# Kernel tuning notes

Hardware: AMD Instinct MI355X
Metric: run time of the kernel (lower is better)

## Reference

```python
"""Hybrid parallel-head-group block for a flow-matching / diffusion generator over latent tokens.

One trunk layer (DEPTH of them) followed by a final RMSNorm. Each layer:
  adaLN: (shift1, scale1, gate1, shift2, scale2, gate2) = SiLU(c) @ W_mod + b_mod (latents),
         and SiLU(c_ctx) @ W_mod + b_mod (context tokens, same weights).
  mixing sub-layer: h = RMSNorm(x) * (1 + scale1) + shift1; p = h @ W_in, whose columns are
    partitioned as [q | k | v | g] for the retention head group and [B | C | h] for the
    short-conv channel group. Retention: 8 heads, 2D rotary on latent q/k, per-head learned
    exponential decay, chunkwise-recurrent form, one scan per direction (own decay per
    direction), directions summed, per-head RMS norm, SiLU(g) output gate. Short conv:
    B * conv3(C * h), depthwise width-3 centred along grid rows. Both group outputs are
    concatenated and mapped by one W_out; x += gate1 * out.
  channel sub-layer: h = RMSNorm(x) * (1 + scale2) + shift2; [a | b] = h @ W_up;
    a = depthwise width-3 centred conv along grid columns (+bias); x += gate2 * (SiLU(a) * b) @ W_down.
  Context tokens (un-noised prefix) use the same weights, read only context tokens; latent
  retention scans start from the final context state of the same direction; convolutions
  treat context and latent as separate sequences.
Inputs: x (BATCH, SEQ, D_MODEL), c (BATCH, D_MODEL), ctx (BATCH, CTX_LEN, D_MODEL), c_ctx (D_MODEL,),
  per-layer weights stacked over DEPTH. Output: (BATCH, SEQ, D_MODEL) latent stream.
"""
import jax, jax.numpy as jnp
from jax import lax
import numpy as np

D_MODEL = 2048
BATCH = 2
SEQ = 8192
DEPTH = 1

GRID_W = 64
CTX_LEN = 256
MIX_WIDTH = D_MODEL
RET_WIDTH = MIX_WIDTH // 2
RET_HEADS = 8
RET_HEAD_DIM = RET_WIDTH // RET_HEADS
CONV_CH = MIX_WIDTH - RET_WIDTH
CONV_TAPS = 3
IN_WIDTH = 4 * RET_WIDTH + 3 * CONV_CH
D_FF = ((8 * D_MODEL // 3 + 255) // 256) * 256
CHUNK = 128
ROPE_THETA = 10000.0
EPS = 1e-6
N_MOD = 6


def rms_norm(x, gain):
    xf = x.astype(jnp.float32)
    y = xf * lax.rsqrt(jnp.mean(xf * xf, axis=-1, keepdims=True) + EPS)
    return (y * gain.astype(jnp.float32)).astype(x.dtype)


def modulate(h, shift, scale):
    return h * (1 + scale) + shift


def split_heads(t):
    b, n, _ = t.shape
    return t.reshape(b, n, RET_HEADS, RET_HEAD_DIM).transpose(0, 2, 1, 3)


def merge_heads(t):
    b, h, n, d = t.shape
    return t.transpose(0, 2, 1, 3).reshape(b, n, h * d)


def head_rms_norm(o):
    of = o.astype(jnp.float32)
    return (of * lax.rsqrt(jnp.mean(of * of, axis=-1, keepdims=True) + EPS)).astype(o.dtype)


def rope1d(x, pos):
    d = x.shape[-1]
    half = d // 2
    freqs = ROPE_THETA ** (-jnp.arange(0, d, 2, dtype=jnp.float32) / d)
    ang = pos[:, None] * freqs[None, :]
    cos = jnp.cos(ang).astype(x.dtype)
    sin = jnp.sin(ang).astype(x.dtype)
    x1, x2 = x[..., :half], x[..., half:]
    return jnp.concatenate([x1 * cos - x2 * sin, x1 * sin + x2 * cos], axis=-1)


def rope2d(x, row, col):
    half = x.shape[-1] // 2
    return jnp.concatenate([rope1d(x[..., :half], row), rope1d(x[..., half:], col)], axis=-1)


def conv3_along(x, w, axis):
    n = x.shape[axis]
    pad = [(0, 0)] * x.ndim
    pad[axis] = (1, 1)
    xp = jnp.pad(x, pad)
    taps = [lax.slice_in_dim(xp, i, i + n, axis=axis) for i in range(CONV_TAPS)]
    return taps[0] * w[0] + taps[1] * w[1] + taps[2] * w[2]


def dwconv3(x, w, rows, vertical):
    if rows is None:
        return conv3_along(x, w, 1)
    b, n, ch = x.shape
    xg = x.reshape(b, rows, GRID_W, ch)
    return conv3_along(xg, w, 1 if vertical else 2).reshape(b, n, ch)


def retention_dir(q, k, v, log_gamma, s0, strict):
    '''Chunkwise-recurrent retention in one scan direction.
    o_i = sum_{j<=i (j<i if strict)} gamma^(i-j) (q_i.k_j) v_j + gamma^(i+1) q_i S0.
    q, k (B,H,N,Dk); v (B,H,N,Dv); log_gamma (H,); s0 (B,H,Dk,Dv). Returns (o, final state).'''
    b, h, n, dk = q.shape
    dv = v.shape[-1]
    nc = n // CHUNK
    dt = q.dtype
    qc = q.reshape(b, h, nc, CHUNK, dk)
    kc = k.reshape(b, h, nc, CHUNK, dk)
    vc = v.reshape(b, h, nc, CHUNK, dv)
    idx = jnp.arange(CHUNK, dtype=jnp.float32)
    rel = idx[:, None] - idx[None, :]
    mask = (rel > 0) if strict else (rel >= 0)
    lg = log_gamma[:, None, None]
    dmat = jnp.where(mask[None], jnp.exp(lg * jnp.maximum(rel, 0.0)[None]), 0.0).astype(dt)
    scores = jnp.einsum('bhnid,bhnjd->bhnij', qc, kc) * dmat[None, :, None]
    inner = jnp.einsum('bhnij,bhnje->bhnie', scores, vc)
    k_decay = jnp.exp(log_gamma[:, None] * (CHUNK - 1.0 - idx)[None]).astype(dt)
    kv = jnp.einsum('bhnjd,hj,bhnje->nbhde', kc, k_decay, vc)
    chunk_decay = jnp.exp(log_gamma * CHUNK).astype(dt)[None, :, None, None]

    def step(s, kv_n):
        return chunk_decay * s + kv_n, s

    s_final, s_prev = lax.scan(step, s0, kv)
    q_decay = jnp.exp(log_gamma[:, None] * (idx + 1.0)[None]).astype(dt)
    cross = jnp.einsum('bhnid,nbhde->bhnie', qc, s_prev) * q_decay[None, :, None, :, None]
    return (inner + cross).reshape(b, h, n, dv), s_final


def context_final_state(k, v, log_gamma, reverse):
    l = k.shape[2]
    t = jnp.arange(l, dtype=jnp.float32)
    expo = t if reverse else (l - 1.0 - t)
    w = jnp.exp(log_gamma[:, None] * expo[None]).astype(k.dtype)
    return jnp.einsum('bhtd,ht,bhte->bhde', k, w, v)


def token_mixers(p, s0_f, s0_b, log_gf, log_gb, conv_w, w_out, rows, grid_pos):
    r, cc = RET_WIDTH, CONV_CH
    q = split_heads(p[..., 0:r])
    k = split_heads(p[..., r:2 * r])
    v = split_heads(p[..., 2 * r:3 * r])
    g = p[..., 3 * r:4 * r]
    bg = p[..., 4 * r:4 * r + cc]
    cg = p[..., 4 * r + cc:4 * r + 2 * cc]
    hv = p[..., 4 * r + 2 * cc:4 * r + 3 * cc]
    if grid_pos is not None:
        q = rope2d(q, grid_pos[0], grid_pos[1])
        k = rope2d(k, grid_pos[0], grid_pos[1])
    k = k * (RET_HEAD_DIM ** -0.5)
    o_f, s_f = retention_dir(q, k, v, log_gf, s0_f, False)
    o_b_rev, s_b = retention_dir(jnp.flip(q, 2), jnp.flip(k, 2), jnp.flip(v, 2), log_gb, s0_b, True)
    o = head_rms_norm(o_f + jnp.flip(o_b_rev, 2))
    ret = merge_heads(o) * jax.nn.silu(g)
    conv = bg * dwconv3(cg * hv, conv_w, rows, vertical=False)
    mix = jnp.concatenate([ret, conv], axis=-1) @ w_out
    return mix, s_f, s_b


def conv_ffn(h, w_up, conv_w, conv_b, w_down, rows):
    u = h @ w_up
    a, b = u[..., :D_FF], u[..., D_FF:]
    a = dwconv3(a, conv_w, rows, vertical=True) + conv_b
    return (jax.nn.silu(a) * b) @ w_down


def setup_inputs(seed: int = 0) -> dict:
    key = jax.random.key(seed)
    ks = jax.random.split(key, 20)
    f32 = jnp.float32

    def nrm(k, shape, scale):
        return jax.random.normal(k, shape, f32) * scale

    decay_logit = jnp.asarray(np.log(2.0 ** (5 + np.arange(RET_HEADS)) - 1.0).astype(np.float32))
    return {
        'x': nrm(ks[0], (BATCH, SEQ, D_MODEL), 1.0),
        'c': nrm(ks[1], (BATCH, D_MODEL), 1.0),
        'ctx': nrm(ks[2], (BATCH, CTX_LEN, D_MODEL), 1.0),
        'c_ctx': nrm(ks[3], (D_MODEL,), 1.0),
        'w_mod': nrm(ks[4], (DEPTH, D_MODEL, N_MOD * D_MODEL), D_MODEL ** -0.5),
        'b_mod': nrm(ks[5], (DEPTH, N_MOD * D_MODEL), 0.01),
        'norm1_g': 1.0 + nrm(ks[6], (DEPTH, D_MODEL), 0.02),
        'w_in': nrm(ks[7], (DEPTH, D_MODEL, IN_WIDTH), D_MODEL ** -0.5),
        'ret_decay_fwd': decay_logit[None] + nrm(ks[8], (DEPTH, RET_HEADS), 0.1),
        'ret_decay_bwd': decay_logit[None] + nrm(ks[9], (DEPTH, RET_HEADS), 0.1),
        'conv_w': nrm(ks[10], (DEPTH, CONV_TAPS, CONV_CH), CONV_TAPS ** -0.5),
        'w_out': nrm(ks[11], (DEPTH, MIX_WIDTH, D_MODEL), MIX_WIDTH ** -0.5),
        'norm2_g': 1.0 + nrm(ks[12], (DEPTH, D_MODEL), 0.02),
        'w_up': nrm(ks[13], (DEPTH, D_MODEL, 2 * D_FF), D_MODEL ** -0.5),
        'ffn_conv_w': nrm(ks[14], (DEPTH, CONV_TAPS, D_FF), CONV_TAPS ** -0.5),
        'ffn_conv_b': nrm(ks[15], (DEPTH, D_FF), 0.01),
        'w_down': nrm(ks[16], (DEPTH, D_FF, D_MODEL), D_FF ** -0.5),
        'final_g': 1.0 + nrm(ks[17], (D_MODEL,), 0.02),
    }


def reference(x, c, ctx, c_ctx, w_mod, b_mod, norm1_g, w_in, ret_decay_fwd, ret_decay_bwd,
              conv_w, w_out, norm2_g, w_up, ffn_conv_w, ffn_conv_b, w_down, final_g):
    b, n, _ = x.shape
    rows = n // GRID_W
    pos = jnp.arange(n, dtype=jnp.int32)
    grid_pos = ((pos // GRID_W).astype(jnp.float32), (pos % GRID_W).astype(jnp.float32))
    r = RET_WIDTH

    for layer in range(DEPTH):
        last = layer == DEPTH - 1
        mod = (jax.nn.silu(c) @ w_mod[layer] + b_mod[layer])[:, None, :]
        mod_c = jax.nn.silu(c_ctx) @ w_mod[layer] + b_mod[layer]
        sh1, sc1, g1, sh2, sc2, g2 = jnp.split(mod, N_MOD, axis=-1)
        csh1, csc1, cg1, csh2, csc2, cg2 = jnp.split(mod_c, N_MOD, axis=-1)
        log_gf = jax.nn.log_sigmoid(ret_decay_fwd[layer].astype(jnp.float32))
        log_gb = jax.nn.log_sigmoid(ret_decay_bwd[layer].astype(jnp.float32))

        hc = modulate(rms_norm(ctx, norm1_g[layer]), csh1, csc1)
        if last:
            pc = hc @ w_in[layer][:, r:3 * r]
            kc = split_heads(pc[..., :r]) * (RET_HEAD_DIM ** -0.5)
            vc = split_heads(pc[..., r:])
            s_f = context_final_state(kc, vc, log_gf, reverse=False)
            s_b = context_final_state(kc, vc, log_gb, reverse=True)
        else:
            zeros = jnp.zeros((b, RET_HEADS, RET_HEAD_DIM, RET_HEAD_DIM), hc.dtype)
            mix_c, s_f, s_b = token_mixers(hc @ w_in[layer], zeros, zeros, log_gf, log_gb,
                                           conv_w[layer], w_out[layer], None, None)
            ctx_mid = ctx + cg1 * mix_c
            hc2 = modulate(rms_norm(ctx_mid, norm2_g[layer]), csh2, csc2)
            ctx_next = ctx_mid + cg2 * conv_ffn(hc2, w_up[layer], ffn_conv_w[layer],
                                                ffn_conv_b[layer], w_down[layer], None)

        h = modulate(rms_norm(x, norm1_g[layer]), sh1, sc1)
        mix, _, _ = token_mixers(h @ w_in[layer], s_f, s_b, log_gf, log_gb,
                                 conv_w[layer], w_out[layer], rows, grid_pos)
        x = x + g1 * mix
        h2 = modulate(rms_norm(x, norm2_g[layer]), sh2, sc2)
        x = x + g2 * conv_ffn(h2, w_up[layer], ffn_conv_w[layer], ffn_conv_b[layer],
                              w_down[layer], rows)
        if not last:
            ctx = ctx_next

    return rms_norm(x, final_g)
```

## Files before the change

### kernel.hip

```cpp
#include <hip/hip_runtime.h>
#include <cstdio>
#include <cstdint>

#ifndef ONE_LAUNCH
#define ONE_LAUNCH 1
#endif

namespace pg8 {
#define PG8_LAS __attribute__((address_space(3)))
typedef unsigned short bf16_t;
typedef short bf16x8 __attribute__((ext_vector_type(8)));
typedef float f32x4 __attribute__((ext_vector_type(4)));
typedef unsigned u32x4 __attribute__((ext_vector_type(4)));
constexpr int BM = 256, BK = 64, HALF = 128, HTB = HALF * BK * 2, STAGE_BYTES = 8 * HTB, NXCD = 8, WGM = 8;

__host__ __device__ __forceinline__ int lds_byte(int r, int c) { const int st = (r >> 4) * 2 + (c >> 5), rr = r & 15, cc = c & 31, ob = rr * 64 + cc * 2; return st * 1024 + (ob ^ (((ob >> 9) & 1) << 5)); }
__host__ __device__ __forceinline__ void stage_rc(int b, int& R, int& C) { const int st = b / 1024, sb = b % 1024, swz = sb ^ (((sb >> 9) & 1) << 5); R = (st >> 1) * 16 + swz / 64; C = (st & 1) * 32 + (swz % 64) / 2; }
__host__ __device__ __forceinline__ int perm32(int rho) { const int n = rho >> 4, i = rho & 15; return 8 * (i >> 2) + 4 * n + (i & 3); }

struct Unit { int pm, pn; };
struct Gemm { const bf16_t* A; const bf16_t* Bt; int M, N, K; };

struct StaticOrder {
    int nM, nN, nwg, G, c;
    __host__ __device__ void init(int M, int N, int G_, int c_) { nM = M / BM; nN = N / BM; nwg = nM * nN; G = G_; c = c_; }
    __host__ __device__ bool next(int i, Unit& u) const {
        const long L = (long)i * G + c; if (L >= nwg) return false;
        int wgid = (int)L; { const int q = nwg / NXCD, r = nwg % NXCD, xcd = wgid % NXCD, off = wgid / NXCD; wgid = (xcd < r ? xcd * (q + 1) : r * (q + 1) + (xcd - r) * q) + off; }
        const int nig = WGM * nN, gid = wgid / nig, fm = gid * WGM, gsz = (nM - fm) < WGM ? (nM - fm) : WGM;
        u.pm = fm + ((wgid % nig) % gsz); u.pn = (wgid % nig) / gsz; return true;
    }
    __device__ __forceinline__ void a_ready(const Unit&) const {}
    __device__ __forceinline__ void done(const Unit&) const {}
};

__device__ __forceinline__ unsigned cvt_pk_bf16(float lo, float hi) { unsigned r; asm volatile("v_cvt_pk_bf16_f32 %0, %1, %2" : "=v"(r) : "v"(lo), "v"(hi)); return r; }


struct EpiBf16R {
    static constexpr bool PERM = true, AFTER_DRAIN = false;
    bf16_t* O; int ldc; int split_cols; size_t split_stride;
    const float* cosT; const float* sinT; int rope_hi; int sc_lo, sc_hi; float sc;
    __device__ __forceinline__ void operator()(const f32x4 (&acc)[2][2][4][2], const Unit& u, int wr, int wc, int fr, int fq) const {
        const int row0 = u.pm * BM + wr * 64 + fr; int colt = u.pn * BM; bf16_t* base = O;
        if (split_cols) { const int t = colt / split_cols; base += (size_t)t * split_stride; colt -= t * split_cols; }
        const int col0 = colt + wc * 32 + 8 * fq;
        const bool rope = u.pn < rope_hi; const float s = (u.pn >= sc_lo && u.pn < sc_hi) ? sc : 1.f;
        const int ti = 16 * (wc & 1) + 4 * fq;
#pragma unroll
        for (int ai = 0; ai < 2; ++ai)
#pragma unroll
            for (int m = 0; m < 4; ++m) {
                const int r = row0 + ai * HALF + m * 16;
                f32x4 cs = (f32x4){1.f, 1.f, 1.f, 1.f}, sn = (f32x4){0.f, 0.f, 0.f, 0.f};
                if (rope) { const int ntok = r & 8191; const int pos = (wc >> 1) ? (ntok & 63) : (ntok >> 6); cs = *(const f32x4*)(cosT + pos * 32 + ti); sn = *(const f32x4*)(sinT + pos * 32 + ti); }
                bf16_t* rowp = base + (size_t)r * ldc + col0;
#pragma unroll
                for (int bj = 0; bj < 2; ++bj) {
                    const f32x4 v0 = acc[ai][bj][m][0], v1 = acc[ai][bj][m][1]; f32x4 o0, o1;
                    o0[0] = v0[0] * cs[0] - v0[1] * sn[0]; o0[1] = v0[0] * sn[0] + v0[1] * cs[0];
                    o0[2] = v0[2] * cs[1] - v0[3] * sn[1]; o0[3] = v0[2] * sn[1] + v0[3] * cs[1];
                    o1[0] = v1[0] * cs[2] - v1[1] * sn[2]; o1[1] = v1[0] * sn[2] + v1[1] * cs[2];
                    o1[2] = v1[2] * cs[3] - v1[3] * sn[3]; o1[3] = v1[2] * sn[3] + v1[3] * cs[3];
                    o0 = o0 * s; o1 = o1 * s;
                    u32x4 w; w.x = cvt_pk_bf16(o0[0], o0[1]); w.y = cvt_pk_bf16(o0[2], o0[3]); w.z = cvt_pk_bf16(o1[0], o1[1]); w.w = cvt_pk_bf16(o1[2], o1[3]);
                    *(u32x4*)(rowp + bj * HALF) = w; }
            }
    }
};
struct EpiRes {
    static constexpr bool PERM = false, AFTER_DRAIN = false;
    const float* base; float* out; int ldc; const float* gate; int gate_bstride;
    __device__ __forceinline__ void operator()(const f32x4 (&acc)[2][2][4][2], const Unit& u, int wr, int wc, int fr, int fq) const {
        const int row0 = u.pm * BM + wr * 64 + fr, col0 = u.pn * BM + wc * 32 + 4 * fq;
        const float* gp = gate + (size_t)((u.pm * BM) >> 13) * gate_bstride + col0;
        f32x4 gv[2][2];
#pragma unroll
        for (int bj = 0; bj < 2; ++bj)
#pragma unroll
            for (int n = 0; n < 2; ++n) gv[bj][n] = *(const f32x4*)(gp + bj * HALF + n * 16);
#pragma unroll
        for (int ai = 0; ai < 2; ++ai)
#pragma unroll
            for (int m = 0; m < 4; ++m) { const size_t off = (size_t)(row0 + ai * HALF + m * 16) * ldc + col0;
#pragma unroll
                for (int bj = 0; bj < 2; ++bj)
#pragma unroll
                    for (int n = 0; n < 2; ++n) { const f32x4 bs = *(const f32x4*)(base + off + bj * HALF + n * 16); *(f32x4*)(out + off + bj * HALF + n * 16) = bs + gv[bj][n] * acc[ai][bj][m][n]; }
                if (m & 1) asm volatile("" ::: "memory"); }
    }
};

template <class Epi, class Sched, bool ALIGN_EPI = false, bool SP2 = false>
__device__ __forceinline__ void gemm_phase(PG8_LAS unsigned char* lds, const Gemm g, const Sched& S, const Epi& E) {
    const int tid = threadIdx.x, wid = __builtin_amdgcn_readfirstlane(tid >> 6), lane = tid & 63, wr = wid >> 2, wc = wid & 3, fr = lane & 15, fq = lane >> 4;
    const int K = g.K, nt = K / BK;
    unsigned voffA[2], voffB[2];
#pragma unroll
    for (int i = 0; i < 2; ++i) { int R, C; stage_rc(tid * 16 + i * 8192, R, C); const int Rb = Epi::PERM ? ((R & ~31) + perm32(R & 31)) : R;
        voffA[i] = (unsigned)(R * K + C) * 2u; voffB[i] = (unsigned)(Rb * K + C) * 2u; }
    const size_t kstep = (size_t)(BK * 2);
    const size_t hstep = (size_t)HALF * K * 2;
    const size_t tstep = 2 * hstep;
    const unsigned ldsw = (unsigned)wid * 1024u;
    const int aoff = lds_byte(wr * 64 + fr, fq * 8), boff = lds_byte(wc * 32 + fr, fq * 8);
#define PG8_SA(b, h) (((b) * 2 + (h)) * HTB)
#define PG8_SB(b, h) ((4 + (b) * 2 + (h)) * HTB)
#define PG8_STAGE(bufoff, gbase, voff) do { _Pragma("unroll") for (int _i = 0; _i < 2; ++_i) \
        __builtin_amdgcn_global_load_lds((const unsigned*)((const char*)(gbase) + (voff)[_i]), (PG8_LAS unsigned*)(lds + (bufoff) + ldsw + _i * 8192), 16, 0, 0); } while (0)
#define PG8_LDA(dst, b, h) do { _Pragma("unroll") for (int m = 0; m < 4; ++m) _Pragma("unroll") for (int k = 0; k < 2; ++k) dst[m][k] = *(const PG8_LAS bf16x8*)(lds + PG8_SA(b, h) + aoff + m * 2048 + k * 1024); } while (0)
#define PG8_LDB(dst, b, h) do { _Pragma("unroll") for (int n = 0; n < 2; ++n) _Pragma("unroll") for (int k = 0; k < 2; ++k) dst[n][k] = *(const PG8_LAS bf16x8*)(lds + PG8_SB(b, h) + boff + n * 2048 + k * 1024); } while (0)
#define PG8_MMA(ai, bj, At, Bt) do { __builtin_amdgcn_s_setprio(1); _Pragma("unroll") for (int m = 0; m < 4; ++m) _Pragma("unroll") for (int n = 0; n < 2; ++n) _Pragma("unroll") for (int k = 0; k < 2; ++k) \
        acc[ai][bj][m][n] = __builtin_amdgcn_mfma_f32_16x16x32_bf16(Bt[n][k], At[m][k], acc[ai][bj][m][n], 0, 0, 0); __builtin_amdgcn_s_setprio(0); } while (0)
#define PG8_WAIT_V(n) asm volatile("s_waitcnt vmcnt(" #n ")" ::: "memory")
#define PG8_WAIT_L(n) asm volatile("s_waitcnt lgkmcnt(" #n ")" ::: "memory")
#define PG8_BAR __builtin_amdgcn_s_barrier()
#define PG8_SCHED __builtin_amdgcn_sched_barrier(0)
    Unit cur, nxt; int ui = 0;
    if (!S.next(0, cur)) return;
    f32x4 acc[2][2][4][2];
#pragma unroll
    for (int a = 0; a < 2; ++a)
#pragma unroll
        for (int b = 0; b < 2; ++b)
#pragma unroll
            for (int m = 0; m < 4; ++m)
#pragma unroll
                for (int n = 0; n < 2; ++n) acc[a][b][m][n] = (f32x4){0.f, 0.f, 0.f, 0.f};
    bf16x8 At[4][2], B0[2][2], B1[2][2];
    const char* cA = (const char*)g.A + (size_t)cur.pm * tstep; const char* cB = (const char*)g.Bt + (size_t)cur.pn * tstep;
    S.a_ready(cur);
    if constexpr (SP2) {
        PG8_STAGE(PG8_SB(0, 0), cB, voffB); PG8_STAGE(PG8_SB(0, 1), cB + hstep, voffB); PG8_STAGE(PG8_SA(0, 0), cA, voffA); PG8_STAGE(PG8_SA(0, 1), cA + hstep, voffA);
        if (wr == 1) PG8_BAR;
        PG8_WAIT_V(2); PG8_BAR;
        PG8_STAGE(PG8_SB(1, 0), cB + kstep, voffB); PG8_STAGE(PG8_SA(1, 0), cA + kstep, voffA); PG8_STAGE(PG8_SB(1, 1), cB + hstep + kstep, voffB);
        PG8_WAIT_V(6); PG8_BAR;
    } else {
        PG8_STAGE(PG8_SB(0, 0), cB, voffB); PG8_STAGE(PG8_SA(0, 0), cA, voffA); PG8_STAGE(PG8_SB(0, 1), cB + hstep, voffB); PG8_STAGE(PG8_SA(0, 1), cA + hstep, voffA);
        if (wr == 1) PG8_BAR;
        PG8_WAIT_V(4); PG8_BAR;
        PG8_STAGE(PG8_SB(1, 0), cB + kstep, voffB); PG8_STAGE(PG8_SA(1, 0), cA + kstep, voffA); PG8_STAGE(PG8_SB(1, 1), cB + hstep + kstep, voffB);
        PG8_WAIT_V(6); PG8_BAR;
    }
    for (;;) {
        const bool has_next = S.next(ui + 1, nxt);
        const char* nA = has_next ? (const char*)g.A + (size_t)nxt.pm * tstep : cA; const char* nB = has_next ? (const char*)g.Bt + (size_t)nxt.pn * tstep : cB;
        for (int t = 0; t < nt; t += 2) {
            const bool last = (t == nt - 2);
            const char* a1 = cA + (size_t)(t + 1) * kstep;
            const char* a2 = last ? nA : cA + (size_t)(t + 2) * kstep; const char* b2 = last ? nB : cB + (size_t)(t + 2) * kstep;
            const char* a3 = a2 + kstep; const char* b3 = b2 + kstep;
            if (last && has_next) S.a_ready(nxt);
            if constexpr (SP2) {
            PG8_LDB(B0, 0, 0); PG8_LDB(B1, 0, 1); PG8_SCHED; PG8_LDA(At, 0, 0); PG8_STAGE(PG8_SA(1, 1), a1 + hstep, voffA);
            PG8_WAIT_V(8); PG8_WAIT_L(0); PG8_BAR; PG8_MMA(0, 0, At, B0); PG8_MMA(0, 1, At, B1); PG8_BAR; PG8_SCHED;
            PG8_LDA(At, 0, 1); PG8_STAGE(PG8_SB(0, 0), b2, voffB); PG8_STAGE(PG8_SB(0, 1), b2 + hstep, voffB); PG8_STAGE(PG8_SA(0, 0), a2, voffA);
            PG8_WAIT_V(8); PG8_WAIT_L(0); PG8_BAR; PG8_MMA(1, 0, At, B0); PG8_MMA(1, 1, At, B1); PG8_BAR; PG8_SCHED;
            PG8_LDB(B0, 1, 0); PG8_LDB(B1, 1, 1); PG8_SCHED; PG8_LDA(At, 1, 0); PG8_STAGE(PG8_SA(0, 1), a2 + hstep, voffA);
            PG8_WAIT_V(8); PG8_WAIT_L(0); PG8_BAR; PG8_MMA(0, 0, At, B0); PG8_MMA(0, 1, At, B1); PG8_BAR; PG8_SCHED;
            PG8_LDA(At, 1, 1); PG8_STAGE(PG8_SB(1, 0), b3, voffB); PG8_STAGE(PG8_SB(1, 1), b3 + hstep, voffB); PG8_STAGE(PG8_SA(1, 0), a3, voffA);
            PG8_WAIT_V(8); PG8_WAIT_L(0); PG8_BAR; PG8_MMA(1, 0, At, B0); PG8_MMA(1, 1, At, B1); PG8_BAR; PG8_SCHED;
            } else {
            PG8_LDB(B0, 0, 0); PG8_SCHED; PG8_LDA(At, 0, 0); PG8_STAGE(PG8_SA(1, 1), a1 + hstep, voffA);
            PG8_WAIT_L(8); PG8_BAR; PG8_WAIT_L(0); PG8_MMA(0, 0, At, B0); PG8_BAR; PG8_SCHED;
            PG8_LDB(B1, 0, 1); PG8_STAGE(PG8_SB(0, 0), b2, voffB);
            PG8_BAR; PG8_WAIT_L(0); PG8_MMA(0, 1, At, B1); PG8_BAR;
            PG8_LDA(At, 0, 1); PG8_STAGE(PG8_SA(0, 0), a2, voffA);
            PG8_BAR; PG8_WAIT_L(0); PG8_MMA(1, 0, At, B0); PG8_BAR; PG8_SCHED;
            PG8_STAGE(PG8_SB(0, 1), b2 + hstep, voffB);
            PG8_WAIT_V(6); PG8_BAR; PG8_MMA(1, 1, At, B1); PG8_BAR;
            PG8_LDB(B0, 1, 0); PG8_SCHED; PG8_LDA(At, 1, 0); PG8_STAGE(PG8_SA(0, 1), a2 + hstep, voffA);
            PG8_WAIT_L(8); PG8_BAR; PG8_WAIT_L(0); PG8_MMA(0, 0, At, B0); PG8_BAR; PG8_SCHED;
            PG8_LDB(B1, 1, 1); PG8_STAGE(PG8_SB(1, 0), b3, voffB);
            PG8_BAR; PG8_WAIT_L(0); PG8_MMA(0, 1, At, B1); PG8_BAR;
            PG8_LDA(At, 1, 1); PG8_STAGE(PG8_SA(1, 0), a3, voffA);
            PG8_BAR; PG8_WAIT_L(0); PG8_MMA(1, 0, At, B0); PG8_BAR; PG8_SCHED;
            PG8_STAGE(PG8_SB(1, 1), b3 + hstep, voffB);
            PG8_WAIT_V(6); PG8_BAR; PG8_MMA(1, 1, At, B1); PG8_BAR;
            }
        }
        if constexpr (ALIGN_EPI) { if (wr == 0) PG8_BAR; }
        if constexpr (!Epi::AFTER_DRAIN) { E(acc, cur, wr, wc, fr, fq); S.done(cur); }
        if (!has_next) break;
#pragma unroll
        for (int a = 0; a < 2; ++a)
#pragma unroll
            for (int b = 0; b < 2; ++b)
#pragma unroll
                for (int m = 0; m < 4; ++m)
#pragma unroll
                    for (int n = 0; n < 2; ++n) acc[a][b][m][n] = (f32x4){0.f, 0.f, 0.f, 0.f};
        cur = nxt; cA = nA; cB = nB; ++ui;
        if constexpr (ALIGN_EPI) { if (wr == 1) PG8_BAR; }
    }
    PG8_WAIT_V(0);
    if constexpr (!ALIGN_EPI) { if (wr == 0) PG8_BAR; }
    PG8_BAR;
#undef PG8_SA
#undef PG8_SB
#undef PG8_STAGE
#undef PG8_LDA
#undef PG8_LDB
#undef PG8_MMA
#undef PG8_WAIT_V
#undef PG8_WAIT_L
#undef PG8_BAR
#undef PG8_SCHED
}
}

constexpr int NWAVES = 8, NTHR = 512;
constexpr int BATCH = 2, SEQ = 8192, D = 2048, M = BATCH * SEQ, CTXL = 256, MC = BATCH * CTXL;
constexpr int RW = 1024, NH = 8, DH = 128, CCH = 1024, INW = 7168, DFF = 5632, NUP = 2 * DFF, NCHK = 64, CHK = 128;
constexpr int NMOD = 6 * D;
constexpr float EPS = 1e-6f;
constexpr float KSCALE = 0.08838834764831845f;
constexpr int NSL = 8;

constexpr size_t MiB = 1u << 20;
constexpr size_t WS_CTL = 0, CTL_ZERO_BYTES = 1 * MiB;
constexpr size_t WS_COS = 1 * MiB, WS_SIN = WS_COS + 16384, WS_PW = WS_COS + 32768, WS_MODF = WS_COS + 65536, WS_MODP = WS_COS + 262144;
constexpr int PWS = 260;
constexpr size_t WS_WOUT = 4 * MiB, WS_WUP = 12 * MiB, WS_WDN = 56 * MiB, WS_XN = 78 * MiB, WS_HC = 142 * MiB, WS_KVC = 144 * MiB, WS_BIG = 146 * MiB;
constexpr size_t WS_P = WS_BIG, WS_CAT = WS_BIG + 224 * MiB, WS_WIN = WS_CAT  , WS_UA = WS_BIG, WS_UB = WS_BIG + 176 * MiB;
constexpr size_t WS_END = WS_BIG + 352 * MiB;
static_assert(WS_MODP + (size_t)NSL * 3 * NMOD * 4 <= WS_WOUT, "tables");
constexpr int CW_BAR = 4096;

constexpr int LDS_BYTES = 147456;
constexpr int MISC_OFF = LDS_BYTES - 256;

#define GAS __attribute__((address_space(1)))
#define LAS __attribute__((address_space(3)))
typedef unsigned short bf16;
typedef unsigned v4u __attribute__((ext_vector_type(4)));
typedef unsigned v2u __attribute__((ext_vector_type(2)));
typedef float f32x4 __attribute__((ext_vector_type(4)));
typedef GAS unsigned gu32;
#define LDS_WAIT() asm volatile("s_waitcnt lgkmcnt(0)" ::: "memory")
#define VM_WAIT() asm volatile("s_waitcnt vmcnt(0)" ::: "memory")
__device__ __forceinline__ unsigned f2bf(float f) { unsigned u = __builtin_bit_cast(unsigned, f); return (u + 0x7fffu + ((u >> 16) & 1u)) >> 16; }
__device__ __forceinline__ unsigned pk2(float lo, float hi) { return f2bf(lo) | (f2bf(hi) << 16); }
__device__ __forceinline__ float bflo(unsigned w) { return __builtin_bit_cast(float, w << 16); }
__device__ __forceinline__ float bfhi(unsigned w) { return __builtin_bit_cast(float, w & 0xffff0000u); }
__device__ __forceinline__ float bf1(bf16 h) { return __builtin_bit_cast(float, ((unsigned)h) << 16); }
__device__ __forceinline__ float silu_f(float x) { return x / (1.f + __expf(-x)); }
__device__ __forceinline__ float wave_sum(float v) {
#pragma unroll
    for (int o = 1; o < 64; o <<= 1) v += __shfl_xor(v, o);
    return v;
}

#define XB_TMO      128
#define XB_XCNT(j)  (256  + 64 * (j))
#define XB_XSUB(j)  (1280 + 64 * (j))
#define XB_XGEN(j)  (2304 + 64 * (j))
#define XB_TOP      3328
#define XB_TOPGEN   3392
#define XCD_BAR_WORDS 3456
#define XB_SPIN_CAP (1u << 18)
__device__ __forceinline__ unsigned xb_ld(unsigned* p)              { return __hip_atomic_load(p, __ATOMIC_RELAXED, __HIP_MEMORY_SCOPE_AGENT); }
__device__ __forceinline__ unsigned xb_add(unsigned* p, unsigned v) { return __hip_atomic_fetch_add(p, v, __ATOMIC_RELAXED, __HIP_MEMORY_SCOPE_AGENT); }
__device__ __forceinline__ unsigned xb_xcc_id() { return (unsigned)__builtin_amdgcn_s_getreg((3 << 11) | 20) & 0xFu; }
#define XB_SPIN(cond, bar) do { unsigned _sp = 0; while (cond) { __builtin_amdgcn_s_sleep(1); \
    if ((++_sp & 255u) == 0u) { if (xb_ld(&(bar)[XB_TMO])) break; if (_sp > XB_SPIN_CAP) { atomicAdd(&(bar)[XB_TMO], 1u); break; } } } } while (0)
struct XcdBarrier { unsigned* bar; unsigned x; volatile LAS unsigned* st; };
__device__ __forceinline__ XcdBarrier xcd_barrier_post(unsigned* bar, volatile LAS unsigned* st) {
    XcdBarrier b; b.bar = bar; b.x = xb_xcc_id(); b.st = st;
    if (threadIdx.x == 0) (void)xb_add(&bar[XB_XCNT(b.x)], 1u);
    return b;
}
__device__ __forceinline__ void xcd_barrier_complete(unsigned* bar, unsigned x, unsigned& nloc, unsigned& nx) {
    const unsigned G = gridDim.x * gridDim.y * gridDim.z;
    unsigned sum, cnt, mine, sp = 0u;
    for (;;) {
        sum = 0u; cnt = 0u; mine = 0u;
#pragma unroll
        for (unsigned j = 0; j < 16; ++j) { const unsigned c = xb_ld(&bar[XB_XCNT(j)]); sum += c; cnt += (c > 0u) ? 1u : 0u; mine = (j == x) ? c : mine; }
        if (sum == G) break;
        __builtin_amdgcn_s_sleep(1);
        if ((++sp & 255u) == 0u) { if (xb_ld(&bar[XB_TMO])) break; if (sp > XB_SPIN_CAP) { atomicAdd(&bar[XB_TMO], 1u); break; } }
    }
    nloc = mine > 0u ? mine : 1u; nx = cnt > 0u ? cnt : 1u;
}
__device__ __forceinline__ void xcd_barrier(const XcdBarrier& b) {
    asm volatile("s_waitcnt vmcnt(0)" ::: "memory");
    __syncthreads();
    if (threadIdx.x == 0) {
        unsigned* bar = b.bar;
        __builtin_amdgcn_s_waitcnt(0);
        unsigned nloc = b.st[0], nx = b.st[1];
        if (nloc == 0u) { xcd_barrier_complete(bar, b.x, nloc, nx); b.st[0] = nloc; b.st[1] = nx; }
        const unsigned old = xb_add(&bar[XB_XSUB(b.x)], 1u);
        const unsigned gen = old / nloc;
        if (old + 1u == (gen + 1u) * nloc) {
            __builtin_amdgcn_fence(__ATOMIC_RELEASE, "agent");
            asm volatile("s_waitcnt vmcnt(0)" ::: "memory");
            const unsigned og = xb_add(&bar[XB_TOP], 1u);
            const unsigned tg = og / nx;
            if (og + 1u == (tg + 1u) * nx) xb_add(&bar[XB_TOPGEN], 1u);
            else XB_SPIN(xb_ld(&bar[XB_TOPGEN]) == tg, bar);
            __builtin_amdgcn_fence(__ATOMIC_ACQUIRE, "agent");
            xb_add(&bar[XB_XGEN(b.x)], 1u);
            asm volatile("s_waitcnt vmcnt(0)" ::: "memory");
        } else {
            XB_SPIN(xb_ld(&bar[XB_XGEN(b.x)]) == gen, bar);
            __builtin_amdgcn_fence(__ATOMIC_ACQUIRE, "agent");
            asm volatile("s_waitcnt vmcnt(0)" ::: "memory");
        }
    }
    __syncthreads();
}

struct Args { const float* in[18]; float* out; unsigned char* ws; int ph_lo, ph_hi; };
enum { IN_X = 0, IN_C, IN_CTX, IN_CCTX, IN_WMOD, IN_BMOD, IN_G1, IN_WIN, IN_DECF, IN_DECB, IN_CONVW, IN_WOUT, IN_G2, IN_WUP, IN_FCW, IN_FCB, IN_WDN, IN_GF };
enum { PH_PRO = 0, PH_NORM1, PH_GEMM_IN, PH_KV, PH_SCAN, PH_RETOUT, PH_GEMM_OUT, PH_NORM2, PH_GEMM_UP, PH_GATE, PH_GEMM_DN, PH_FNORM, NPH };

template <bool PERMQK>
__device__ __forceinline__ void p0_transpose_item(const float* W, int K, int N, bf16* WT, LAS float* scr, int item, int lane) {
    const int nblk = N / 32, kb = item / nblk, nb = item % nblk, k0 = 64 * kb, n0 = 32 * nb;
#pragma unroll 8
    for (int i = 0; i < 32; ++i) { const int kk = 2 * i + (lane >> 5); scr[kk * 33 + (lane & 31)] = W[(size_t)(k0 + kk) * N + n0 + (lane & 31)]; }
    LDS_WAIT(); asm volatile("" ::: "memory");
    const int c = lane & 7;
#pragma unroll
    for (int j = 0; j < 4; ++j) { const int n = (lane >> 3) + 8 * j; const LAS float* s = scr + (8 * c) * 33 + n;
        v4u o; o.x = pk2(s[0 * 33], s[1 * 33]); o.y = pk2(s[2 * 33], s[3 * 33]); o.z = pk2(s[4 * 33], s[5 * 33]); o.w = pk2(s[6 * 33], s[7 * 33]);
        int ng = n0 + n;
        if (PERMQK) { if (ng < 2 * RW) ng = (ng & ~63) + 2 * (ng & 31) + ((ng >> 5) & 1); }
        *(GAS v4u*)(WT + (size_t)ng * K + k0 + 8 * c) = o; }
    LDS_WAIT(); asm volatile("" ::: "memory");
}

__device__ __forceinline__ void norm_row_bf16(const float* xrow, bf16* orow, const LAS float* mulT, const LAS float* addT, int lane) {
    const GAS f32x4* xr = (const GAS f32x4*)xrow + lane;
    f32x4 v[8]; float s = 0.f;
#pragma unroll
    for (int j = 0; j < 8; ++j) { v[j] = xr[64 * j]; s += (v[j].x * v[j].x + v[j].y * v[j].y) + (v[j].z * v[j].z + v[j].w * v[j].w); }
    const float rstd = rsqrtf(wave_sum(s) * (1.f / D) + EPS);
    GAS v2u* o8 = (GAS v2u*)orow + lane;
#pragma unroll
    for (int j = 0; j < 8; ++j) { const f32x4 mu = *(const LAS f32x4*)(mulT + 4 * (lane + 64 * j)), ad = *(const LAS f32x4*)(addT + 4 * (lane + 64 * j));
        const f32x4 y = v[j] * rstd * mu + ad; v2u w; w.x = pk2(y.x, y.y); w.y = pk2(y.z, y.w); o8[64 * j] = w; }
}

__global__ void __launch_bounds__(NTHR, 2) fwd_kernel(Args args) {
    extern __shared__ __attribute__((aligned(16))) unsigned char lds_raw[];
    LAS unsigned char* lds = (LAS unsigned char*)lds_raw;
    volatile LAS unsigned* MISC = (volatile LAS unsigned*)(lds + MISC_OFF);
    const int tid = threadIdx.x, lane = tid & 63, wave = __builtin_amdgcn_readfirstlane(tid >> 6);
    const int G = gridDim.x, bx = blockIdx.x;
    const int gw = bx * NWAVES + wave, NGW = G * NWAVES;
    const int gtid = bx * NTHR + tid, NGT = G * NTHR;
    unsigned char* ws = args.ws;
    const float* x = args.in[IN_X]; float* out = args.out;
    float* COS = (float*)(ws + WS_COS); float* SIN = (float*)(ws + WS_SIN); float* PW = (float*)(ws + WS_PW);
    float* MODF = (float*)(ws + WS_MODF); float* MODP = (float*)(ws + WS_MODP);
    bf16* WIN_T = (bf16*)(ws + WS_WIN); bf16* WOUT_T = (bf16*)(ws + WS_WOUT); bf16* WUP_T = (bf16*)(ws + WS_WUP); bf16* WDN_T = (bf16*)(ws + WS_WDN);
    bf16* XN = (bf16*)(ws + WS_XN); bf16* HC = (bf16*)(ws + WS_HC); bf16* KVC = (bf16*)(ws + WS_KVC);
    bf16* P = (bf16*)(ws + WS_P); bf16* CAT = (bf16*)(ws + WS_CAT); bf16* UA = (bf16*)(ws + WS_UA); bf16* UB = (bf16*)(ws + WS_UB);
    float* KVS = out;

    if (tid < 64) MISC[tid] = 0u;
    __syncthreads();
#if ONE_LAUNCH
    XcdBarrier bar = xcd_barrier_post((unsigned*)(ws + WS_CTL) + CW_BAR, MISC + 8);
#define GRID_BAR() xcd_barrier(bar)
#else
#define GRID_BAR() do {} while (0)
#endif
    const int lo = args.ph_lo, hi = args.ph_hi;
#ifndef PHMASK
#define PHMASK 0xFFF
#endif
#define IN(k) (((PHMASK >> (k)) & 1) && lo <= (k) && (k) < hi)
#define BOTH(k) (IN(k) && IN((k) + 1))

    if (IN(PH_PRO)) {
        LAS float* scr = (LAS float*)(lds + wave * 16384);
        constexpr int I_IN = (D / 64) * (INW / 32), I_OUT = (D / 64) * (D / 32), I_UP = (D / 64) * (NUP / 32), I_DN = (DFF / 64) * (D / 32), I_GV = NSL * (NMOD / 256);
        constexpr int NIT = I_IN + I_OUT + I_UP + I_DN + I_GV;
        for (int it = gw; it < NIT; it += NGW) {
            int r = it;
            if (r < I_IN) { p0_transpose_item<true>(args.in[IN_WIN], D, INW, WIN_T, scr, r, lane); continue; } r -= I_IN;
            if (r < I_OUT) { p0_transpose_item<false>(args.in[IN_WOUT], D, D, WOUT_T, scr, r, lane); continue; } r -= I_OUT;
            if (r < I_UP) { p0_transpose_item<false>(args.in[IN_WUP], D, NUP, WUP_T, scr, r, lane); continue; } r -= I_UP;
            if (r < I_DN) { p0_transpose_item<false>(args.in[IN_WDN], DFF, D, WDN_T, scr, r, lane); continue; } r -= I_DN;
            {
                const int s = r / (NMOD / 256), cgp = r % (NMOD / 256), col = cgp * 256 + lane * 4;
                f32x4 a0 = (f32x4){0.f, 0.f, 0.f, 0.f}, a1 = a0, a2 = a0;
                for (int kb = 0; kb < 4; ++kb) {
                    const int kbase = s * 256 + kb * 64;
                    const float c0 = silu_f(args.in[IN_C][kbase + lane]), c1 = silu_f(args.in[IN_C][D + kbase + lane]), c2 = silu_f(args.in[IN_CCTX][kbase + lane]);
                    const float* wp = args.in[IN_WMOD] + (size_t)kbase * NMOD + col;
#pragma unroll 8
                    for (int kk = 0; kk < 64; ++kk) {
                        const f32x4 w = *(const f32x4*)(wp + (size_t)kk * NMOD);
                        const float b0 = __shfl(c0, kk), b1 = __shfl(c1, kk), b2 = __shfl(c2, kk);
                        a0 += w * b0; a1 += w * b1; a2 += w * b2;
                    }
                }
                *(f32x4*)(MODP + ((size_t)(s * 3 + 0)) * NMOD + col) = a0;
                *(f32x4*)(MODP + ((size_t)(s * 3 + 1)) * NMOD + col) = a1;
                *(f32x4*)(MODP + ((size_t)(s * 3 + 2)) * NMOD + col) = a2;
            }
        }
        if (gtid < 4096) { const int pos = gtid >> 5, i = gtid & 31; const float fr = powf(10000.f, -(float)i / 32.f); const float ang = (float)pos * fr; COS[gtid] = cosf(ang); SIN[gtid] = sinf(ang); }
        else if (gtid < 4096 + 2 * NH * 257) { const int idx = gtid - 4096, dir = idx / (NH * 257), h = (idx / 257) % NH, k = idx % 257;
            const float lg0 = args.in[dir ? IN_DECB : IN_DECF][h]; const float lg = fminf(lg0, 0.f) - log1pf(expf(-fabsf(lg0)));
            PW[(dir * NH + h) * PWS + k] = expf(lg * (float)k); }
        if (BOTH(PH_PRO)) GRID_BAR();
    }

    if (IN(PH_NORM1)) {
        LAS float* mulT = (LAS float*)lds;
        LAS float* addT = (LAS float*)(lds + 3 * D * 4);
        for (int i = tid; i < 3 * D; i += NTHR) { const int r = i / D, k = i % D;
            float sh = args.in[IN_BMOD][k], sc = args.in[IN_BMOD][D + k];
#pragma unroll
            for (int s = 0; s < NSL; ++s) { sh += MODP[(size_t)(s * 3 + r) * NMOD + k]; sc += MODP[(size_t)(s * 3 + r) * NMOD + D + k]; }
            mulT[i] = args.in[IN_G1][k] * (1.f + sc); addT[i] = sh; }
        for (int i = gtid; i < 3 * NMOD; i += NGT) { const int r = i / NMOD, col = i % NMOD; float a = args.in[IN_BMOD][col];
#pragma unroll
            for (int s = 0; s < NSL; ++s) a += MODP[(size_t)(s * 3 + r) * NMOD + col];
            MODF[i] = a; }
        __syncthreads();
        for (int m = gw; m < M + MC; m += NGW) {
            if (m < M) { const int b = m >> 13; norm_row_bf16(x + (size_t)m * D, XN + (size_t)m * D, mulT + b * D, addT + b * D, lane); }
            else { const int mc = m - M; norm_row_bf16(args.in[IN_CTX] + (size_t)mc * D, HC + (size_t)mc * D, mulT + 2 * D, addT + 2 * D, lane); }
        }
        if (BOTH(PH_NORM1)) GRID_BAR();
    }

    if (IN(PH_GEMM_IN)) {
        __syncthreads();
        { pg8::Gemm g{XN, WIN_T, M, INW, D}; pg8::StaticOrder S; S.init(M, INW, G, bx);
          pg8::EpiBf16R E{P, INW, 0, 0, COS, SIN, 8, 4, 8, KSCALE};
          pg8::gemm_phase<pg8::EpiBf16R, pg8::StaticOrder, true, true>(lds, g, S, E); }
        { pg8::Gemm g{HC, WIN_T + (size_t)RW * D, MC, 2 * RW, D}; pg8::StaticOrder S; S.init(MC, 2 * RW, G, bx);
          pg8::EpiBf16R E{KVC, 2 * RW, 0, 0, COS, SIN, 0, 0, 4, KSCALE};
          pg8::gemm_phase<pg8::EpiBf16R, pg8::StaticOrder, true, true>(lds, g, S, E); }
        if (BOTH(PH_GEMM_IN)) GRID_BAR();
    }

    if (IN(PH_KV)) {
        __syncthreads();
        LAS float* Kf = (LAS float*)lds;
        LAS float* Vf = (LAS float*)(lds + 65536);
        for (int item = bx; item < BATCH * NH * NCHK; item += G) {
            const int b = item >> 9, h = (item >> 6) & 7, ch = item & 63;
            const size_t tok0 = (size_t)b * SEQ + (size_t)ch * CHK;
#pragma unroll
            for (int i = 0; i < 4; ++i) { const int p = tid + NTHR * i, row = p >> 4, c16 = p & 15;
                const v4u kq = *(const GAS v4u*)(P + (tok0 + row) * INW + RW + h * DH + c16 * 8);
                const v4u vq = *(const GAS v4u*)(P + (tok0 + row) * INW + 2 * RW + h * DH + c16 * 8);
                LAS f32x4* kd = (LAS f32x4*)(Kf + row * 128 + c16 * 8); LAS f32x4* vd = (LAS f32x4*)(Vf + row * 128 + c16 * 8);
                kd[0] = (f32x4){bflo(kq.x), bfhi(kq.x), bflo(kq.y), bfhi(kq.y)}; kd[1] = (f32x4){bflo(kq.z), bfhi(kq.z), bflo(kq.w), bfhi(kq.w)};
                vd[0] = (f32x4){bflo(vq.x), bfhi(vq.x), bflo(vq.y), bfhi(vq.y)}; vd[1] = (f32x4){bflo(vq.z), bfhi(vq.z), bflo(vq.w), bfhi(vq.w)}; }
            __syncthreads();
            const int dk0 = (tid >> 4) * 4, dv0 = (tid & 15) * 8;
            float af[4][8], ab[4][8];
#pragma unroll
            for (int a = 0; a < 4; ++a)
#pragma unroll
                for (int c = 0; c < 8; ++c) { af[a][c] = 0.f; ab[a][c] = 0.f; }
            const float* pwf = PW + (0 * NH + h) * PWS; const float* pwb = PW + (1 * NH + h) * PWS;
            for (int j = 0; j < CHK; ++j) {
                const float wf = pwf[127 - j], wb = pwb[j];
                const f32x4 k4 = *(const LAS f32x4*)(Kf + j * 128 + dk0);
                const f32x4 v0 = *(const LAS f32x4*)(Vf + j * 128 + dv0), v1 = *(const LAS f32x4*)(Vf + j * 128 + dv0 + 4);
#pragma unroll
                for (int a = 0; a < 4; ++a) { const float kf = k4[a] * wf, kb = k4[a] * wb;
#pragma unroll
                    for (int c = 0; c < 4; ++c) { af[a][c] += kf * v0[c]; af[a][c + 4] += kf * v1[c]; ab[a][c] += kb * v0[c]; ab[a][c + 4] += kb * v1[c]; } }
            }
            float* of = KVS + ((((size_t)(0 * BATCH + b) * NH + h) * NCHK + ch) * DH) * DH;
            float* ob = KVS + ((((size_t)(1 * BATCH + b) * NH + h) * NCHK + ch) * DH) * DH;
#pragma unroll
            for (int a = 0; a < 4; ++a) {
                *(f32x4*)(of + (size_t)(dk0 + a) * DH + dv0) = (f32x4){af[a][0], af[a][1], af[a][2], af[a][3]}; *(f32x4*)(of + (size_t)(dk0 + a) * DH + dv0 + 4) = (f32x4){af[a][4], af[a][5], af[a][6], af[a][7]};
                *(f32x4*)(ob + (size_t)(dk0 + a) * DH + dv0) = (f32x4){ab[a][0], ab[a][1], ab[a][2], ab[a][3]}; *(f32x4*)(ob + (size_t)(dk0 + a) * DH + dv0 + 4) = (f32x4){ab[a][4], ab[a][5], ab[a][6], ab[a][7]}; }
            __syncthreads();
        }
        for (int item = bx; item < M / 64; item += G) {
            const int c8 = tid & 127, tg = tid >> 7;
            const size_t n0 = (size_t)item * 64 + tg * 16;
            const float* cw = args.in[IN_CONVW];
            float w0[8], w1[8], w2[8];
#pragma unroll
            for (int e = 0; e < 8; ++e) { w0[e] = cw[c8 * 8 + e]; w1[e] = cw[CCH + c8 * 8 + e]; w2[e] = cw[2 * CCH + c8 * 8 + e]; }
            float pv[8], cv[8], nv[8];
            auto ldch = [&](size_t n, float* o) { const v4u cq = *(const GAS v4u*)(P + n * INW + 5 * RW + c8 * 8), hq = *(const GAS v4u*)(P + n * INW + 6 * RW + c8 * 8);
                o[0] = bflo(cq.x) * bflo(hq.x); o[1] = bfhi(cq.x) * bfhi(hq.x); o[2] = bflo(cq.y) * bflo(hq.y); o[3] = bfhi(cq.y) * bfhi(hq.y);
                o[4] = bflo(cq.z) * bflo(hq.z); o[5] = bfhi(cq.z) * bfhi(hq.z); o[6] = bflo(cq.w) * bflo(hq.w); o[7] = bfhi(cq.w) * bfhi(hq.w); };
            if (tg > 0) ldch(n0 - 1, pv); else {
#pragma unroll
                for (int e = 0; e < 8; ++e) pv[e] = 0.f; }
            ldch(n0, cv);
            for (int t = 0; t < 16; ++t) {
                const size_t n = n0 + t;
                if ((n & 63) != 63) ldch(n + 1, nv); else {
#pragma unroll
                    for (int e = 0; e < 8; ++e) nv[e] = 0.f; }
                const v4u bq = *(const GAS v4u*)(P + n * INW + 4 * RW + c8 * 8);
                float bb[8] = {bflo(bq.x), bfhi(bq.x), bflo(bq.y), bfhi(bq.y), bflo(bq.z), bfhi(bq.z), bflo(bq.w), bfhi(bq.w)};
                float o[8];
#pragma unroll
                for (int e = 0; e < 8; ++e) { o[e] = bb[e] * (w0[e] * pv[e] + w1[e] * cv[e] + w2[e] * nv[e]); pv[e] = cv[e]; cv[e] = nv[e]; }
                v4u w; w.x = pk2(o[0], o[1]); w.y = pk2(o[2], o[3]); w.z = pk2(o[4], o[5]); w.w = pk2(o[6], o[7]);
                *(GAS v4u*)(CAT + n * D + RW + c8 * 8) = w;
            }
        }
        if (BOTH(PH_KV)) GRID_BAR();
    }

    if (IN(PH_SCAN)) {
        for (int e4 = gtid; e4 < 2 * BATCH * NH * DH * DH / 4; e4 += NGT) {
            const int dv4 = e4 & 31, dk = (e4 >> 5) & 127, h = (e4 >> 12) & 7, b = (e4 >> 15) & 1, dir = e4 >> 16;
            const float* pw = PW + (dir * NH + h) * PWS;
            f32x4 s = (f32x4){0.f, 0.f, 0.f, 0.f};
            for (int t = 0; t < CTXL; ++t) {
                const float w = dir ? pw[t] : pw[CTXL - 1 - t];
                const bf16* row = KVC + (size_t)(b * CTXL + t) * (2 * RW);
                const float kk = bf1(row[h * DH + dk]) * w;
                const v2u vq = *(const GAS v2u*)(row + RW + h * DH + dv4 * 4);
                s += (f32x4){bflo(vq.x), bfhi(vq.x), bflo(vq.y), bfhi(vq.y)} * kk;
            }
            const float cd = pw[CHK];
            float* base = KVS + (((size_t)(dir * BATCH + b) * NH + h) * NCHK) * DH * DH + (size_t)dk * DH + dv4 * 4;
#pragma unroll 8
            for (int i = 0; i < NCHK; ++i) {
                const int n = dir ? (NCHK - 1 - i) : i;
                f32x4* p = (f32x4*)(base + (size_t)n * DH * DH);
                const f32x4 t = *p; *p = s; s = s * cd + t;
            }
        }
        if (BOTH(PH_SCAN)) GRID_BAR();
    }

    if (IN(PH_RETOUT)) {
        __syncthreads();
        constexpr int LS = 136;
        LAS bf16* Qs = (LAS bf16*)lds; LAS bf16* Ks = Qs + 128 * LS; LAS bf16* Vs = Ks + 128 * LS; LAS bf16* Ps = Vs + 128 * LS;
        LAS float* pwl = (LAS float*)(lds + 4 * 128 * LS * 2);
        for (int item = bx; item < BATCH * NH * NCHK; item += G) {
            const int b = item >> 9, h = (item >> 6) & 7, ch = item & 63;
            const size_t tok0 = (size_t)b * SEQ + (size_t)ch * CHK;
#pragma unroll
            for (int i = 0; i < 4; ++i) { const int p = tid + NTHR * i, row = p >> 4, c16 = p & 15;
                *(LAS v4u*)(Qs + row * LS + c16 * 8) = *(const GAS v4u*)(P + (tok0 + row) * INW + h * DH + c16 * 8);
                *(LAS v4u*)(Ks + row * LS + c16 * 8) = *(const GAS v4u*)(P + (tok0 + row) * INW + RW + h * DH + c16 * 8);
                *(LAS v4u*)(Vs + row * LS + c16 * 8) = *(const GAS v4u*)(P + (tok0 + row) * INW + 2 * RW + h * DH + c16 * 8); }
            if (tid < 2 * 129) { const int dir = tid / 129, k = tid % 129; pwl[dir * 132 + k] = PW[(dir * NH + h) * PWS + k]; }
            __syncthreads();
            const int ig = tid >> 4, jl = tid & 15;
#pragma unroll 1
            for (int half = 0; half < 2; ++half) {
                float sc[4][4];
#pragma unroll
                for (int a = 0; a < 4; ++a)
#pragma unroll
                    for (int c = 0; c < 4; ++c) sc[a][c] = 0.f;
#pragma unroll 1
                for (int d8 = 0; d8 < 16; ++d8) {
                    v4u q[4], k[4];
#pragma unroll
                    for (int a = 0; a < 4; ++a) q[a] = *(const LAS v4u*)(Qs + (4 * ig + a) * LS + d8 * 8);
#pragma unroll
                    for (int c = 0; c < 4; ++c) k[c] = *(const LAS v4u*)(Ks + (jl + 16 * (4 * half + c)) * LS + d8 * 8);
#pragma unroll
                    for (int a = 0; a < 4; ++a)
#pragma unroll
                        for (int c = 0; c < 4; ++c) {
                            sc[a][c] += bflo(q[a].x) * bflo(k[c].x) + bfhi(q[a].x) * bfhi(k[c].x) + bflo(q[a].y) * bflo(k[c].y) + bfhi(q[a].y) * bfhi(k[c].y)
                                      + bflo(q[a].z) * bflo(k[c].z) + bfhi(q[a].z) * bfhi(k[c].z) + bflo(q[a].w) * bflo(k[c].w) + bfhi(q[a].w) * bfhi(k[c].w); }
                }
#pragma unroll
                for (int a = 0; a < 4; ++a)
#pragma unroll
                    for (int c = 0; c < 4; ++c) { const int i = 4 * ig + a, j = jl + 16 * (4 * half + c);
                        const float dm = (j <= i) ? pwl[i - j] : pwl[132 + (j - i)];
                        Ps[i * LS + j] = (bf16)f2bf(sc[a][c] * dm); }
            }
            __syncthreads();
            {
                const int dv0 = 8 * jl;
                float o[4][8];
#pragma unroll
                for (int a = 0; a < 4; ++a)
#pragma unroll
                    for (int c = 0; c < 8; ++c) o[a][c] = 0.f;
#pragma unroll 1
                for (int j8 = 0; j8 < 16; ++j8) {
                    v4u p[4];
#pragma unroll
                    for (int a = 0; a < 4; ++a) p[a] = *(const LAS v4u*)(Ps + (4 * ig + a) * LS + j8 * 8);
#pragma unroll
                    for (int jj = 0; jj < 8; ++jj) {
                        const v4u vq = *(const LAS v4u*)(Vs + (j8 * 8 + jj) * LS + dv0);
                        const float vv[8] = {bflo(vq.x), bfhi(vq.x), bflo(vq.y), bfhi(vq.y), bflo(vq.z), bfhi(vq.z), bflo(vq.w), bfhi(vq.w)};
#pragma unroll
                        for (int a = 0; a < 4; ++a) { const unsigned pw_ = (jj >> 1) == 0 ? p[a].x : (jj >> 1) == 1 ? p[a].y : (jj >> 1) == 2 ? p[a].z : p[a].w;
                            const float pa = (jj & 1) ? bfhi(pw_) : bflo(pw_);
#pragma unroll
                            for (int c = 0; c < 8; ++c) o[a][c] += pa * vv[c]; }
                    }
                }
                const float* Sf = KVS + ((((size_t)(0 * BATCH + b) * NH + h) * NCHK + ch) * DH) * DH;
                const float* Sb = KVS + ((((size_t)(1 * BATCH + b) * NH + h) * NCHK + ch) * DH) * DH;
                float qdf[4], qdb[4];
#pragma unroll
                for (int a = 0; a < 4; ++a) { const int i = 4 * ig + a; qdf[a] = pwl[i + 1]; qdb[a] = pwl[132 + (CHK - i)]; }
#pragma unroll 1
                for (int kp = 0; kp < 64; ++kp) {
                    unsigned qw[4];
#pragma unroll
                    for (int a = 0; a < 4; ++a) qw[a] = *(const LAS unsigned*)(Qs + (4 * ig + a) * LS + kp * 2);
#pragma unroll
                    for (int kk = 0; kk < 2; ++kk) {
                        const int dk = kp * 2 + kk;
                        const f32x4 f0 = *(const f32x4*)(Sf + (size_t)dk * DH + dv0), f1 = *(const f32x4*)(Sf + (size_t)dk * DH + dv0 + 4);
                        const f32x4 b0 = *(const f32x4*)(Sb + (size_t)dk * DH + dv0), b1 = *(const f32x4*)(Sb + (size_t)dk * DH + dv0 + 4);
#pragma unroll
                        for (int a = 0; a < 4; ++a) { const float qa = kk ? bfhi(qw[a]) : bflo(qw[a]); const float qaf = qa * qdf[a], qab = qa * qdb[a];
#pragma unroll
                            for (int c = 0; c < 4; ++c) { o[a][c] += qaf * f0[c] + qab * b0[c]; o[a][c + 4] += qaf * f1[c] + qab * b1[c]; } }
                    }
                }
#pragma unroll
                for (int a = 0; a < 4; ++a) { const int i = 4 * ig + a;
                    float ss = 0.f;
#pragma unroll
                    for (int c = 0; c < 8; ++c) ss += o[a][c] * o[a][c];
                    ss += __shfl_xor(ss, 1); ss += __shfl_xor(ss, 2); ss += __shfl_xor(ss, 4); ss += __shfl_xor(ss, 8);
                    const float rstd = rsqrtf(ss * (1.f / DH) + EPS);
                    const v4u gq = *(const GAS v4u*)(P + (tok0 + i) * INW + 3 * RW + h * DH + dv0);
                    const float gg[8] = {bflo(gq.x), bfhi(gq.x), bflo(gq.y), bfhi(gq.y), bflo(gq.z), bfhi(gq.z), bflo(gq.w), bfhi(gq.w)};
                    float r[8];
#pragma unroll
                    for (int c = 0; c < 8; ++c) r[c] = o[a][c] * rstd * silu_f(gg[c]);
                    v4u w; w.x = pk2(r[0], r[1]); w.y = pk2(r[2], r[3]); w.z = pk2(r[4], r[5]); w.w = pk2(r[6], r[7]);
                    *(GAS v4u*)(CAT + (tok0 + i) * D + h * DH + dv0) = w; }
            }
            __syncthreads();
        }
        if (BOTH(PH_RETOUT)) GRID_BAR();
    }

    if (IN(PH_GEMM_OUT)) {
        __syncthreads();
        pg8::Gemm g{CAT, WOUT_T, M, D, D}; pg8::StaticOrder S; S.init(M, D, G, bx);
        pg8::EpiRes E{x, out, D, MODF + 2 * D, NMOD};
        pg8::gemm_phase<pg8::EpiRes, pg8::StaticOrder, true, true>(lds, g, S, E);
        if (BOTH(PH_GEMM_OUT)) GRID_BAR();
    }

    if (IN(PH_NORM2)) {
        __syncthreads();
        LAS float* mulT = (LAS float*)lds; LAS float* addT = (LAS float*)(lds + 2 * D * 4);
        for (int i = tid; i < 2 * D; i += NTHR) { const int r = i / D, k = i % D;
            mulT[i] = args.in[IN_G2][k] * (1.f + MODF[(size_t)r * NMOD + 4 * D + k]); addT[i] = MODF[(size_t)r * NMOD + 3 * D + k]; }
        __syncthreads();
        for (int m = gw; m < M; m += NGW) { const int b = m >> 13; norm_row_bf16(out + (size_t)m * D, XN + (size_t)m * D, mulT + b * D, addT + b * D, lane); }
        if (BOTH(PH_NORM2)) GRID_BAR();
    }

    if (IN(PH_GEMM_UP)) {
        __syncthreads();
        pg8::Gemm g{XN, WUP_T, M, NUP, D}; pg8::StaticOrder S; S.init(M, NUP, G, bx);
        pg8::EpiBf16R E{UA, DFF, DFF, (size_t)(WS_UB - WS_UA) / 2, COS, SIN, 0, 0, 0, 1.f};
        pg8::gemm_phase<pg8::EpiBf16R, pg8::StaticOrder, true, true>(lds, g, S, E);
        if (BOTH(PH_GEMM_UP)) GRID_BAR();
    }

    if (IN(PH_GATE)) {
        const float* fw = args.in[IN_FCW]; const float* fb = args.in[IN_FCB];
        for (int idx = gtid; idx < M * (DFF / 8); idx += NGT) {
            const int n = idx / (DFF / 8), c8 = idx % (DFF / 8), grow = (n & (SEQ - 1)) >> 6;
            const size_t off = (size_t)n * DFF + c8 * 8;
            const v4u z = (v4u){0u, 0u, 0u, 0u};
            const v4u a0 = grow > 0 ? *(const GAS v4u*)(UA + off - (size_t)64 * DFF) : z;
            const v4u a1 = *(const GAS v4u*)(UA + off);
            const v4u a2 = grow < 127 ? *(const GAS v4u*)(UA + off + (size_t)64 * DFF) : z;
            const v4u bq = *(const GAS v4u*)(UB + off);
            const float A0[8] = {bflo(a0.x), bfhi(a0.x), bflo(a0.y), bfhi(a0.y), bflo(a0.z), bfhi(a0.z), bflo(a0.w), bfhi(a0.w)};
            const float A1[8] = {bflo(a1.x), bfhi(a1.x), bflo(a1.y), bfhi(a1.y), bflo(a1.z), bfhi(a1.z), bflo(a1.w), bfhi(a1.w)};
            const float A2[8] = {bflo(a2.x), bfhi(a2.x), bflo(a2.y), bfhi(a2.y), bflo(a2.z), bfhi(a2.z), bflo(a2.w), bfhi(a2.w)};
            const float BB[8] = {bflo(bq.x), bfhi(bq.x), bflo(bq.y), bfhi(bq.y), bflo(bq.z), bfhi(bq.z), bflo(bq.w), bfhi(bq.w)};
            float o[8];
#pragma unroll
            for (int e = 0; e < 8; ++e) { const int c = c8 * 8 + e; const float av = fw[c] * A0[e] + fw[DFF + c] * A1[e] + fw[2 * DFF + c] * A2[e] + fb[c]; o[e] = silu_f(av) * BB[e]; }
            v4u w; w.x = pk2(o[0], o[1]); w.y = pk2(o[2], o[3]); w.z = pk2(o[4], o[5]); w.w = pk2(o[6], o[7]);
            *(GAS v4u*)(UB + off) = w;
        }
        if (BOTH(PH_GATE)) GRID_BAR();
    }

    if (IN(PH_GEMM_DN)) {
        __syncthreads();
        pg8::Gemm g{UB, WDN_T, M, D, DFF}; pg8::StaticOrder S; S.init(M, D, G, bx);
        pg8::EpiRes E{out, out, D, MODF + 5 * D, NMOD};
        pg8::gemm_phase<pg8::EpiRes, pg8::StaticOrder, true, true>(lds, g, S, E);
        if (BOTH(PH_GEMM_DN)) GRID_BAR();
    }

    if (IN(PH_FNORM)) {
        const float* gfin = args.in[IN_GF];
        for (int m = gw; m < M; m += NGW) {
            GAS f32x4* xr = (GAS f32x4*)(out + (size_t)m * D) + lane;
            f32x4 v[8]; float s = 0.f;
#pragma unroll
            for (int j = 0; j < 8; ++j) { v[j] = xr[64 * j]; s += (v[j].x * v[j].x + v[j].y * v[j].y) + (v[j].z * v[j].z + v[j].w * v[j].w); }
            const float rstd = rsqrtf(wave_sum(s) * (1.f / D) + EPS);
#pragma unroll
            for (int j = 0; j < 8; ++j) { const f32x4 gg = *(const f32x4*)(gfin + 4 * (lane + 64 * j)); xr[64 * j] = v[j] * rstd * gg; }
        }
    }
#undef IN
#undef BOTH
}

extern "C" void kernel_launch(void* const* d_in, const int* in_sizes, int n_in, void* d_out, int out_size, void* d_ws, size_t ws_size, hipStream_t stream) {
    static int grid = 0;
    if (grid == 0) {
        if (n_in != 18 || in_sizes[0] != M * D || out_size != M * D || ws_size < WS_END) { fprintf(stderr, "kernel_launch: unexpected shapes/workspace (n_in %d, in0 %d, out %d, ws %zu, need %zu); nothing launched\n", n_in, n_in > 0 ? in_sizes[0] : -1, out_size, ws_size, (size_t)WS_END); grid = -1; return; }
        int dev = 0, cus = 0, per_cu = 0;
        if (hipGetDevice(&dev) != hipSuccess || hipDeviceGetAttribute(&cus, hipDeviceAttributeMultiprocessorCount, dev) != hipSuccess) { grid = -1; return; }
        if (hipFuncSetAttribute((const void*)fwd_kernel, hipFuncAttributeMaxDynamicSharedMemorySize, LDS_BYTES) != hipSuccess) { fprintf(stderr, "kernel_launch: hipFuncSetAttribute failed\n"); grid = -1; return; }
        if (hipOccupancyMaxActiveBlocksPerMultiprocessor(&per_cu, (const void*)fwd_kernel, NTHR, LDS_BYTES) != hipSuccess || per_cu < 1) { fprintf(stderr, "kernel_launch: occupancy query says %d\n", per_cu); per_cu = 1; }
        (void)hipGetLastError();
        grid = cus * (per_cu < 1 ? 1 : 1);
    }
    if (grid < 0) return;
    (void)hipMemsetAsync((char*)d_ws + WS_CTL, 0, CTL_ZERO_BYTES, stream);
    Args a{};
    for (int i = 0; i < 18; ++i) a.in[i] = (const float*)d_in[i];
    a.out = (float*)d_out; a.ws = (unsigned char*)d_ws;
#if ONE_LAUNCH
    a.ph_lo = 0; a.ph_hi = NPH;
    void* kargs[] = {&a};
    hipError_t e = hipLaunchCooperativeKernel((const void*)fwd_kernel, dim3(grid), dim3(NTHR), kargs, LDS_BYTES, stream);
    if (e != hipSuccess) fprintf(stderr, "kernel_launch: cooperative launch failed: %s (grid %d)\n", hipGetErrorString(e), grid);
#else
    for (int p = 0; p < NPH; ++p) { a.ph_lo = p; a.ph_hi = p + 1; hipLaunchKernelGGL(fwd_kernel, dim3(grid), dim3(NTHR), LDS_BYTES, stream, a); }
#endif
}
```

Before: 2.597 ms.

## Move retention chunk-state and intra-chunk attention onto MFMA with bf16 prefix states

The per-chunk KV state build and the retention output (QK^T, PV and the inter-chunk state contribution) now use bf16 MFMA tiles read from swizzled LDS with transposed reads, replacing scalar FMA loops. Decay weights are folded into V before the outer product. The context final state is built chunkwise by the same MFMA path, so the scan no longer loops over all context tokens. The scan writes bf16 prefix states into a separate buffer for the output phase to read. A REP_MASK profiling knob is also added; it is off by default. Storing states in bf16 lowers precision and uses more workspace.

```diff
diff --git a/kernel.hip b/kernel.hip
--- a/kernel.hip
+++ b/kernel.hip
@@ -224,7 +224,9 @@
 constexpr int PWS = 260;
 constexpr size_t WS_WOUT = 4 * MiB, WS_WUP = 12 * MiB, WS_WDN = 56 * MiB, WS_XN = 78 * MiB, WS_HC = 142 * MiB, WS_KVC = 144 * MiB, WS_BIG = 146 * MiB;
 constexpr size_t WS_P = WS_BIG, WS_CAT = WS_BIG + 224 * MiB, WS_WIN = WS_CAT  , WS_UA = WS_BIG, WS_UB = WS_BIG + 176 * MiB;
-constexpr size_t WS_END = WS_BIG + 352 * MiB;
+constexpr size_t WS_SPV = WS_BIG + 288 * MiB;
+constexpr size_t WS_CTXS = WS_BIG + 352 * MiB;
+constexpr size_t WS_END = WS_CTXS + 4 * MiB;
 static_assert(WS_MODP + (size_t)NSL * 3 * NMOD * 4 <= WS_WOUT, "tables");
 constexpr int CW_BAR = 4096;
 
@@ -251,6 +253,20 @@
     for (int o = 1; o < 64; o <<= 1) v += __shfl_xor(v, o);
     return v;
 }
+
+
+typedef short s16x4 __attribute__((ext_vector_type(4)));
+typedef short bf16x8 __attribute__((ext_vector_type(8)));
+__device__ __forceinline__ unsigned off_b(unsigned row, unsigned ch) { return 256u * row + 16u * (ch ^ (((row & 3u) << 2) | ((row >> 2) & 3u))); }
+__device__ __forceinline__ s16x4 tr_rd(LAS unsigned char* p) { return __builtin_bit_cast(s16x4, __builtin_amdgcn_ds_read_tr16_b64_v4i16((LAS s16x4*)p)); }
+__device__ __forceinline__ bf16x8 tr_frag(LAS unsigned char* img, unsigned lane, unsigned Ra, unsigned Rb, unsigned c) {
+    const unsigned q = (lane & 15u) >> 2, p = lane & 3u;
+    const s16x4 lo = tr_rd(img + off_b(Ra + q, 2u * c + (p >> 1)) + 8u * (p & 1u));
+    const s16x4 hi = tr_rd(img + off_b(Rb + q, 2u * c + (p >> 1)) + 8u * (p & 1u));
+    return __builtin_shufflevector(lo, hi, 0, 1, 2, 3, 4, 5, 6, 7);
+}
+__device__ __forceinline__ bf16x8 row_frag(LAS unsigned char* img, unsigned lane, unsigned rb, unsigned s_) { return *(const LAS bf16x8*)(img + off_b(16u * rb + (lane & 15u), 4u * s_ + (lane >> 4))); }
+__device__ __forceinline__ v4u scale_pk8(v4u q, float w) { v4u o; o.x = pk2(bflo(q.x) * w, bfhi(q.x) * w); o.y = pk2(bflo(q.y) * w, bfhi(q.y) * w); o.z = pk2(bflo(q.z) * w, bfhi(q.z) * w); o.w = pk2(bflo(q.w) * w, bfhi(q.w) * w); return o; }
 
 #define XB_TMO      128
 #define XB_XCNT(j)  (256  + 64 * (j))
@@ -360,6 +376,7 @@
     bf16* WIN_T = (bf16*)(ws + WS_WIN); bf16* WOUT_T = (bf16*)(ws + WS_WOUT); bf16* WUP_T = (bf16*)(ws + WS_WUP); bf16* WDN_T = (bf16*)(ws + WS_WDN);
     bf16* XN = (bf16*)(ws + WS_XN); bf16* HC = (bf16*)(ws + WS_HC); bf16* KVC = (bf16*)(ws + WS_KVC);
     bf16* P = (bf16*)(ws + WS_P); bf16* CAT = (bf16*)(ws + WS_CAT); bf16* UA = (bf16*)(ws + WS_UA); bf16* UB = (bf16*)(ws + WS_UB);
+    float* CTXS = (float*)(ws + WS_CTXS); bf16* SPV = (bf16*)(ws + WS_SPV);
     float* KVS = out;
 
     if (tid < 64) MISC[tid] = 0u;
@@ -376,8 +393,13 @@
 #endif
 #define IN(k) (((PHMASK >> (k)) & 1) && lo <= (k) && (k) < hi)
 #define BOTH(k) (IN(k) && IN((k) + 1))
+#ifndef REP_MASK
+#define REP_MASK 0
+#endif
+#define REPS(k) ((((REP_MASK) >> (k)) & 1) + 1)
 
     if (IN(PH_PRO)) {
+      for (int rep_ = 0; rep_ < REPS(PH_PRO); ++rep_) {
         LAS float* scr = (LAS float*)(lds + wave * 16384);
         constexpr int I_IN = (D / 64) * (INW / 32), I_OUT = (D / 64) * (D / 32), I_UP = (D / 64) * (NUP / 32), I_DN = (DFF / 64) * (D / 32), I_GV = NSL * (NMOD / 256);
         constexpr int NIT = I_IN + I_OUT + I_UP + I_DN + I_GV;
@@ -410,10 +432,12 @@
         else if (gtid < 4096 + 2 * NH * 257) { const int idx = gtid - 4096, dir = idx / (NH * 257), h = (idx / 257) % NH, k = idx % 257;
             const float lg0 = args.in[dir ? IN_DECB : IN_DECF][h]; const float lg = fminf(lg0, 0.f) - log1pf(expf(-fabsf(lg0)));
             PW[(dir * NH + h) * PWS + k] = expf(lg * (float)k); }
+      }
         if (BOTH(PH_PRO)) GRID_BAR();
     }
 
     if (IN(PH_NORM1)) {
+      for (int rep_ = 0; rep_ < REPS(PH_NORM1); ++rep_) {
         LAS float* mulT = (LAS float*)lds;
         LAS float* addT = (LAS float*)(lds + 3 * D * 4);
         for (int i = tid; i < 3 * D; i += NTHR) { const int r = i / D, k = i % D;
@@ -430,10 +454,12 @@
             if (m < M) { const int b = m >> 13; norm_row_bf16(x + (size_t)m * D, XN + (size_t)m * D, mulT + b * D, addT + b * D, lane); }
             else { const int mc = m - M; norm_row_bf16(args.in[IN_CTX] + (size_t)mc * D, HC + (size_t)mc * D, mulT + 2 * D, addT + 2 * D, lane); }
         }
+      }
         if (BOTH(PH_NORM1)) GRID_BAR();
     }
 
     if (IN(PH_GEMM_IN)) {
+      for (int rep_ = 0; rep_ < REPS(PH_GEMM_IN); ++rep_) {
         __syncthreads();
         { pg8::Gemm g{XN, WIN_T, M, INW, D}; pg8::StaticOrder S; S.init(M, INW, G, bx);
           pg8::EpiBf16R E{P, INW, 0, 0, COS, SIN, 8, 4, 8, KSCALE};
@@ -441,46 +467,57 @@
         { pg8::Gemm g{HC, WIN_T + (size_t)RW * D, MC, 2 * RW, D}; pg8::StaticOrder S; S.init(MC, 2 * RW, G, bx);
           pg8::EpiBf16R E{KVC, 2 * RW, 0, 0, COS, SIN, 0, 0, 4, KSCALE};
           pg8::gemm_phase<pg8::EpiBf16R, pg8::StaticOrder, true, true>(lds, g, S, E); }
+      }
         if (BOTH(PH_GEMM_IN)) GRID_BAR();
     }
 
     if (IN(PH_KV)) {
-        __syncthreads();
-        LAS float* Kf = (LAS float*)lds;
-        LAS float* Vf = (LAS float*)(lds + 65536);
-        for (int item = bx; item < BATCH * NH * NCHK; item += G) {
-            const int b = item >> 9, h = (item >> 6) & 7, ch = item & 63;
-            const size_t tok0 = (size_t)b * SEQ + (size_t)ch * CHK;
+      for (int rep_ = 0; rep_ < REPS(PH_KV); ++rep_) {
+        __syncthreads();
+        LAS unsigned char* Kimg = lds; LAS unsigned char* Vfimg = lds + 32768; LAS unsigned char* Vbimg = lds + 65536;
+        for (int item = bx; item < BATCH * NH * NCHK + BATCH * NH * 2; item += G) {
+            const bf16* kptr; const bf16* vptr; size_t stride; int wfo, wbo, h; float* outf; float* outb;
+            if (item < BATCH * NH * NCHK) { const int b = item >> 9, ch = item & 63; h = (item >> 6) & 7;
+                kptr = P + ((size_t)b * SEQ + (size_t)ch * CHK) * INW + RW + h * DH; vptr = kptr + RW; stride = INW; wfo = 127; wbo = 0;
+                outf = KVS + ((((size_t)(0 * BATCH + b) * NH + h) * NCHK + ch) * DH) * DH; outb = KVS + ((((size_t)(1 * BATCH + b) * NH + h) * NCHK + ch) * DH) * DH; }
+            else { const int r = item - BATCH * NH * NCHK, b = r >> 4, c = r & 1; h = (r >> 1) & 7;
+                kptr = KVC + ((size_t)b * CTXL + (size_t)c * CHK) * (2 * RW) + h * DH; vptr = kptr + RW; stride = 2 * RW; wfo = CTXL - 1 - CHK * c; wbo = CHK * c;
+                outf = CTXS + ((((size_t)(0 * BATCH + b) * NH + h) * 2 + c) * DH) * DH; outb = CTXS + ((((size_t)(1 * BATCH + b) * NH + h) * 2 + c) * DH) * DH; }
+            const float* pwf = PW + (0 * NH + h) * PWS; const float* pwb = PW + (1 * NH + h) * PWS;
 #pragma unroll
             for (int i = 0; i < 4; ++i) { const int p = tid + NTHR * i, row = p >> 4, c16 = p & 15;
-                const v4u kq = *(const GAS v4u*)(P + (tok0 + row) * INW + RW + h * DH + c16 * 8);
-                const v4u vq = *(const GAS v4u*)(P + (tok0 + row) * INW + 2 * RW + h * DH + c16 * 8);
-                LAS f32x4* kd = (LAS f32x4*)(Kf + row * 128 + c16 * 8); LAS f32x4* vd = (LAS f32x4*)(Vf + row * 128 + c16 * 8);
-                kd[0] = (f32x4){bflo(kq.x), bfhi(kq.x), bflo(kq.y), bfhi(kq.y)}; kd[1] = (f32x4){bflo(kq.z), bfhi(kq.z), bflo(kq.w), bfhi(kq.w)};
-                vd[0] = (f32x4){bflo(vq.x), bfhi(vq.x), bflo(vq.y), bfhi(vq.y)}; vd[1] = (f32x4){bflo(vq.z), bfhi(vq.z), bflo(vq.w), bfhi(vq.w)}; }
+                const v4u kq = *(const GAS v4u*)(kptr + (size_t)row * stride + c16 * 8);
+                const v4u vq = *(const GAS v4u*)(vptr + (size_t)row * stride + c16 * 8);
+                const float wf = pwf[wfo - row], wb = pwb[wbo + row];
+                const unsigned o = off_b(row, c16);
+                *(LAS v4u*)(Kimg + o) = kq; *(LAS v4u*)(Vfimg + o) = scale_pk8(vq, wf); *(LAS v4u*)(Vbimg + o) = scale_pk8(vq, wb); }
             __syncthreads();
-            const int dk0 = (tid >> 4) * 4, dv0 = (tid & 15) * 8;
-            float af[4][8], ab[4][8];
-#pragma unroll
-            for (int a = 0; a < 4; ++a)
-#pragma unroll
-                for (int c = 0; c < 8; ++c) { af[a][c] = 0.f; ab[a][c] = 0.f; }
-            const float* pwf = PW + (0 * NH + h) * PWS; const float* pwb = PW + (1 * NH + h) * PWS;
-            for (int j = 0; j < CHK; ++j) {
-                const float wf = pwf[127 - j], wb = pwb[j];
-                const f32x4 k4 = *(const LAS f32x4*)(Kf + j * 128 + dk0);
-                const f32x4 v0 = *(const LAS f32x4*)(Vf + j * 128 + dv0), v1 = *(const LAS f32x4*)(Vf + j * 128 + dv0 + 4);
-#pragma unroll
-                for (int a = 0; a < 4; ++a) { const float kf = k4[a] * wf, kb = k4[a] * wb;
-#pragma unroll
-                    for (int c = 0; c < 4; ++c) { af[a][c] += kf * v0[c]; af[a][c + 4] += kf * v1[c]; ab[a][c] += kb * v0[c]; ab[a][c + 4] += kb * v1[c]; } }
-            }
-            float* of = KVS + ((((size_t)(0 * BATCH + b) * NH + h) * NCHK + ch) * DH) * DH;
-            float* ob = KVS + ((((size_t)(1 * BATCH + b) * NH + h) * NCHK + ch) * DH) * DH;
-#pragma unroll
-            for (int a = 0; a < 4; ++a) {
-                *(f32x4*)(of + (size_t)(dk0 + a) * DH + dv0) = (f32x4){af[a][0], af[a][1], af[a][2], af[a][3]}; *(f32x4*)(of + (size_t)(dk0 + a) * DH + dv0 + 4) = (f32x4){af[a][4], af[a][5], af[a][6], af[a][7]};
-                *(f32x4*)(ob + (size_t)(dk0 + a) * DH + dv0) = (f32x4){ab[a][0], ab[a][1], ab[a][2], ab[a][3]}; *(f32x4*)(ob + (size_t)(dk0 + a) * DH + dv0 + 4) = (f32x4){ab[a][4], ab[a][5], ab[a][6], ab[a][7]}; }
+            {
+                const unsigned g4 = lane >> 4, fr = lane & 15; const int dkg = wave >> 1, dvh = wave & 1;
+                f32x4 accf[4][2], accb[4][2];
+#pragma unroll
+                for (int mt = 0; mt < 4; ++mt)
+#pragma unroll
+                    for (int nt = 0; nt < 2; ++nt) { accf[mt][nt] = (f32x4){0.f, 0.f, 0.f, 0.f}; accb[mt][nt] = (f32x4){0.f, 0.f, 0.f, 0.f}; }
+#pragma unroll
+                for (int ks = 0; ks < 4; ++ks) {
+                    bf16x8 kf[2];
+#pragma unroll
+                    for (int nt = 0; nt < 2; ++nt) kf[nt] = tr_frag(Kimg, lane, 32 * ks + 8 * g4, 32 * ks + 8 * g4 + 4, 2 * dkg + nt);
+#pragma unroll
+                    for (int mt = 0; mt < 4; ++mt) {
+                        const bf16x8 vf = tr_frag(Vfimg, lane, 32 * ks + 8 * g4, 32 * ks + 8 * g4 + 4, 4 * dvh + mt);
+                        const bf16x8 vb = tr_frag(Vbimg, lane, 32 * ks + 8 * g4, 32 * ks + 8 * g4 + 4, 4 * dvh + mt);
+#pragma unroll
+                        for (int nt = 0; nt < 2; ++nt) { accf[mt][nt] = __builtin_amdgcn_mfma_f32_16x16x32_bf16(vf, kf[nt], accf[mt][nt], 0, 0, 0); accb[mt][nt] = __builtin_amdgcn_mfma_f32_16x16x32_bf16(vb, kf[nt], accb[mt][nt], 0, 0, 0); }
+                    }
+                }
+#pragma unroll
+                for (int mt = 0; mt < 4; ++mt)
+#pragma unroll
+                    for (int nt = 0; nt < 2; ++nt) { const size_t o = (size_t)(16 * (2 * dkg + nt) + fr) * DH + 16 * (4 * dvh + mt) + 4 * g4;
+                        *(f32x4*)(outf + o) = accf[mt][nt]; *(f32x4*)(outb + o) = accb[mt][nt]; }
+            }
             __syncthreads();
         }
         for (int item = bx; item < M / 64; item += G) {
@@ -512,169 +549,155 @@
                 *(GAS v4u*)(CAT + n * D + RW + c8 * 8) = w;
             }
         }
+      }
         if (BOTH(PH_KV)) GRID_BAR();
     }
 
     if (IN(PH_SCAN)) {
+      for (int rep_ = 0; rep_ < REPS(PH_SCAN); ++rep_) {
         for (int e4 = gtid; e4 < 2 * BATCH * NH * DH * DH / 4; e4 += NGT) {
             const int dv4 = e4 & 31, dk = (e4 >> 5) & 127, h = (e4 >> 12) & 7, b = (e4 >> 15) & 1, dir = e4 >> 16;
             const float* pw = PW + (dir * NH + h) * PWS;
-            f32x4 s = (f32x4){0.f, 0.f, 0.f, 0.f};
-            for (int t = 0; t < CTXL; ++t) {
-                const float w = dir ? pw[t] : pw[CTXL - 1 - t];
-                const bf16* row = KVC + (size_t)(b * CTXL + t) * (2 * RW);
-                const float kk = bf1(row[h * DH + dk]) * w;
-                const v2u vq = *(const GAS v2u*)(row + RW + h * DH + dv4 * 4);
-                s += (f32x4){bflo(vq.x), bfhi(vq.x), bflo(vq.y), bfhi(vq.y)} * kk;
-            }
+            const float* c0 = CTXS + ((((size_t)(dir * BATCH + b) * NH + h) * 2 + 0) * DH) * DH + (size_t)dk * DH + dv4 * 4;
+            f32x4 s = *(const f32x4*)c0 + *(const f32x4*)(c0 + (size_t)DH * DH);
             const float cd = pw[CHK];
-            float* base = KVS + (((size_t)(dir * BATCH + b) * NH + h) * NCHK) * DH * DH + (size_t)dk * DH + dv4 * 4;
+            const size_t boff = (((size_t)(dir * BATCH + b) * NH + h) * NCHK) * DH * DH + (size_t)dk * DH + dv4 * 4;
 #pragma unroll 8
             for (int i = 0; i < NCHK; ++i) {
                 const int n = dir ? (NCHK - 1 - i) : i;
-                f32x4* p = (f32x4*)(base + (size_t)n * DH * DH);
-                const f32x4 t = *p; *p = s; s = s * cd + t;
-            }
-        }
+                const f32x4 t = *(const f32x4*)(KVS + boff + (size_t)n * DH * DH);
+                v2u w; w.x = pk2(s.x, s.y); w.y = pk2(s.z, s.w);
+                *(GAS v2u*)(SPV + boff + (size_t)n * DH * DH) = w;
+                s = s * cd + t;
+            }
+        }
+      }
         if (BOTH(PH_SCAN)) GRID_BAR();
     }
 
     if (IN(PH_RETOUT)) {
-        __syncthreads();
-        constexpr int LS = 136;
-        LAS bf16* Qs = (LAS bf16*)lds; LAS bf16* Ks = Qs + 128 * LS; LAS bf16* Vs = Ks + 128 * LS; LAS bf16* Ps = Vs + 128 * LS;
-        LAS float* pwl = (LAS float*)(lds + 4 * 128 * LS * 2);
+      for (int rep_ = 0; rep_ < REPS(PH_RETOUT); ++rep_) {
+        __syncthreads();
+        LAS unsigned char* Qi = lds; LAS unsigned char* Ki = lds + 32768; LAS unsigned char* Vi = lds + 65536; LAS unsigned char* Si = lds + 98304;
+        LAS float* pwl = (LAS float*)(lds + 131072);
         for (int item = bx; item < BATCH * NH * NCHK; item += G) {
             const int b = item >> 9, h = (item >> 6) & 7, ch = item & 63;
             const size_t tok0 = (size_t)b * SEQ + (size_t)ch * CHK;
-#pragma unroll
-            for (int i = 0; i < 4; ++i) { const int p = tid + NTHR * i, row = p >> 4, c16 = p & 15;
-                *(LAS v4u*)(Qs + row * LS + c16 * 8) = *(const GAS v4u*)(P + (tok0 + row) * INW + h * DH + c16 * 8);
-                *(LAS v4u*)(Ks + row * LS + c16 * 8) = *(const GAS v4u*)(P + (tok0 + row) * INW + RW + h * DH + c16 * 8);
-                *(LAS v4u*)(Vs + row * LS + c16 * 8) = *(const GAS v4u*)(P + (tok0 + row) * INW + 2 * RW + h * DH + c16 * 8); }
+            const bf16* qptr = P + tok0 * INW + h * DH;
+            const bf16* sfp = SPV + ((((size_t)(0 * BATCH + b) * NH + h) * NCHK + ch) * DH) * DH;
+            const bf16* sbp = SPV + ((((size_t)(1 * BATCH + b) * NH + h) * NCHK + ch) * DH) * DH;
+            v4u sbq[4];
+#pragma unroll
+            for (int i = 0; i < 4; ++i) { const int p = tid + NTHR * i, row = p >> 4, c16 = p & 15; const unsigned o = off_b(row, c16);
+                *(LAS v4u*)(Qi + o) = *(const GAS v4u*)(qptr + (size_t)row * INW + c16 * 8);
+                *(LAS v4u*)(Ki + o) = *(const GAS v4u*)(qptr + (size_t)row * INW + RW + c16 * 8);
+                *(LAS v4u*)(Vi + o) = *(const GAS v4u*)(qptr + (size_t)row * INW + 2 * RW + c16 * 8);
+                *(LAS v4u*)(Si + o) = *(const GAS v4u*)(sfp + (size_t)row * DH + c16 * 8);
+                sbq[i] = *(const GAS v4u*)(sbp + (size_t)row * DH + c16 * 8); }
             if (tid < 2 * 129) { const int dir = tid / 129, k = tid % 129; pwl[dir * 132 + k] = PW[(dir * NH + h) * PWS + k]; }
             __syncthreads();
-            const int ig = tid >> 4, jl = tid & 15;
-#pragma unroll 1
-            for (int half = 0; half < 2; ++half) {
-                float sc[4][4];
-#pragma unroll
-                for (int a = 0; a < 4; ++a)
-#pragma unroll
-                    for (int c = 0; c < 4; ++c) sc[a][c] = 0.f;
-#pragma unroll 1
-                for (int d8 = 0; d8 < 16; ++d8) {
-                    v4u q[4], k[4];
-#pragma unroll
-                    for (int a = 0; a < 4; ++a) q[a] = *(const LAS v4u*)(Qs + (4 * ig + a) * LS + d8 * 8);
-#pragma unroll
-                    for (int c = 0; c < 4; ++c) k[c] = *(const LAS v4u*)(Ks + (jl + 16 * (4 * half + c)) * LS + d8 * 8);
-#pragma unroll
-                    for (int a = 0; a < 4; ++a)
-#pragma unroll
-                        for (int c = 0; c < 4; ++c) {
-                            sc[a][c] += bflo(q[a].x) * bflo(k[c].x) + bfhi(q[a].x) * bfhi(k[c].x) + bflo(q[a].y) * bflo(k[c].y) + bfhi(q[a].y) * bfhi(k[c].y)
-                                      + bflo(q[a].z) * bflo(k[c].z) + bfhi(q[a].z) * bfhi(k[c].z) + bflo(q[a].w) * bflo(k[c].w) + bfhi(q[a].w) * bfhi(k[c].w); }
-                }
-#pragma unroll
-                for (int a = 0; a < 4; ++a)
-#pragma unroll
-                    for (int c = 0; c < 4; ++c) { const int i = 4 * ig + a, j = jl + 16 * (4 * half + c);
-                        const float dm = (j <= i) ? pwl[i - j] : pwl[132 + (j - i)];
-                        Ps[i * LS + j] = (bf16)f2bf(sc[a][c] * dm); }
+            const unsigned g4 = lane >> 4, fr = lane & 15; const int i_in = 16 * wave + (int)fr;
+            bf16x8 qf[4];
+#pragma unroll
+            for (int ks = 0; ks < 4; ++ks) qf[ks] = row_frag(Qi, lane, wave, ks);
+            f32x4 sc[8];
+#pragma unroll
+            for (int jt = 0; jt < 8; ++jt) { sc[jt] = (f32x4){0.f, 0.f, 0.f, 0.f};
+#pragma unroll
+                for (int ks = 0; ks < 4; ++ks) sc[jt] = __builtin_amdgcn_mfma_f32_16x16x32_bf16(row_frag(Ki, lane, jt, ks), qf[ks], sc[jt], 0, 0, 0); }
+            __syncthreads();
+#pragma unroll
+            for (int i = 0; i < 4; ++i) { const int p = tid + NTHR * i, row = p >> 4, c16 = p & 15; *(LAS v4u*)(Ki + off_b(row, c16)) = sbq[i]; }
+            bf16x8 pf[4];
+#pragma unroll
+            for (int ks = 0; ks < 4; ++ks) {
+                float pv[8];
+#pragma unroll
+                for (int hf = 0; hf < 2; ++hf)
+#pragma unroll
+                    for (int rg = 0; rg < 4; ++rg) { const int j = 16 * (2 * ks + hf) + 4 * (int)g4 + rg;
+                        const float dm = (j <= i_in) ? pwl[i_in - j] : pwl[132 + (j - i_in)];
+                        pv[4 * hf + rg] = sc[2 * ks + hf][rg] * dm; }
+                v4u w; w.x = pk2(pv[0], pv[1]); w.y = pk2(pv[2], pv[3]); w.z = pk2(pv[4], pv[5]); w.w = pk2(pv[6], pv[7]);
+                pf[ks] = __builtin_bit_cast(bf16x8, w);
+            }
+            f32x4 o[8];
+#pragma unroll
+            for (int nt = 0; nt < 8; ++nt) { o[nt] = (f32x4){0.f, 0.f, 0.f, 0.f};
+#pragma unroll
+                for (int ks = 0; ks < 4; ++ks) o[nt] = __builtin_amdgcn_mfma_f32_16x16x32_bf16(tr_frag(Vi, lane, 32 * ks + 4 * g4, 32 * ks + 16 + 4 * g4, nt), pf[ks], o[nt], 0, 0, 0); }
+            {
+                const float qd = pwl[i_in + 1]; bf16x8 qs[4];
+#pragma unroll
+                for (int ks = 0; ks < 4; ++ks) qs[ks] = __builtin_bit_cast(bf16x8, scale_pk8(__builtin_bit_cast(v4u, qf[ks]), qd));
+#pragma unroll
+                for (int nt = 0; nt < 8; ++nt)
+#pragma unroll
+                    for (int ks = 0; ks < 4; ++ks) o[nt] = __builtin_amdgcn_mfma_f32_16x16x32_bf16(tr_frag(Si, lane, 32 * ks + 8 * g4, 32 * ks + 8 * g4 + 4, nt), qs[ks], o[nt], 0, 0, 0);
             }
             __syncthreads();
             {
-                const int dv0 = 8 * jl;
-                float o[4][8];
-#pragma unroll
-                for (int a = 0; a < 4; ++a)
-#pragma unroll
-                    for (int c = 0; c < 8; ++c) o[a][c] = 0.f;
-#pragma unroll 1
-                for (int j8 = 0; j8 < 16; ++j8) {
-                    v4u p[4];
-#pragma unroll
-                    for (int a = 0; a < 4; ++a) p[a] = *(const LAS v4u*)(Ps + (4 * ig + a) * LS + j8 * 8);
-#pragma unroll
-                    for (int jj = 0; jj < 8; ++jj) {
-                        const v4u vq = *(const LAS v4u*)(Vs + (j8 * 8 + jj) * LS + dv0);
-                        const float vv[8] = {bflo(vq.x), bfhi(vq.x), bflo(vq.y), bfhi(vq.y), bflo(vq.z), bfhi(vq.z), bflo(vq.w), bfhi(vq.w)};
-#pragma unroll
-                        for (int a = 0; a < 4; ++a) { const unsigned pw_ = (jj >> 1) == 0 ? p[a].x : (jj >> 1) == 1 ? p[a].y : (jj >> 1) == 2 ? p[a].z : p[a].w;
-                            const float pa = (jj & 1) ? bfhi(pw_) : bflo(pw_);
-#pragma unroll
-                            for (int c = 0; c < 8; ++c) o[a][c] += pa * vv[c]; }
-                    }
-                }
-                const float* Sf = KVS + ((((size_t)(0 * BATCH + b) * NH + h) * NCHK + ch) * DH) * DH;
-                const float* Sb = KVS + ((((size_t)(1 * BATCH + b) * NH + h) * NCHK + ch) * DH) * DH;
-                float qdf[4], qdb[4];
-#pragma unroll
-                for (int a = 0; a < 4; ++a) { const int i = 4 * ig + a; qdf[a] = pwl[i + 1]; qdb[a] = pwl[132 + (CHK - i)]; }
-#pragma unroll 1
-                for (int kp = 0; kp < 64; ++kp) {
-                    unsigned qw[4];
-#pragma unroll
-                    for (int a = 0; a < 4; ++a) qw[a] = *(const LAS unsigned*)(Qs + (4 * ig + a) * LS + kp * 2);
-#pragma unroll
-                    for (int kk = 0; kk < 2; ++kk) {
-                        const int dk = kp * 2 + kk;
-                        const f32x4 f0 = *(const f32x4*)(Sf + (size_t)dk * DH + dv0), f1 = *(const f32x4*)(Sf + (size_t)dk * DH + dv0 + 4);
-                        const f32x4 b0 = *(const f32x4*)(Sb + (size_t)dk * DH + dv0), b1 = *(const f32x4*)(Sb + (size_t)dk * DH + dv0 + 4);
-#pragma unroll
-                        for (int a = 0; a < 4; ++a) { const float qa = kk ? bfhi(qw[a]) : bflo(qw[a]); const float qaf = qa * qdf[a], qab = qa * qdb[a];
-#pragma unroll
-                            for (int c = 0; c < 4; ++c) { o[a][c] += qaf * f0[c] + qab * b0[c]; o[a][c + 4] += qaf * f1[c] + qab * b1[c]; } }
-                    }
-                }
-#pragma unroll
-                for (int a = 0; a < 4; ++a) { const int i = 4 * ig + a;
-                    float ss = 0.f;
-#pragma unroll
-                    for (int c = 0; c < 8; ++c) ss += o[a][c] * o[a][c];
-                    ss += __shfl_xor(ss, 1); ss += __shfl_xor(ss, 2); ss += __shfl_xor(ss, 4); ss += __shfl_xor(ss, 8);
-                    const float rstd = rsqrtf(ss * (1.f / DH) + EPS);
-                    const v4u gq = *(const GAS v4u*)(P + (tok0 + i) * INW + 3 * RW + h * DH + dv0);
-                    const float gg[8] = {bflo(gq.x), bfhi(gq.x), bflo(gq.y), bfhi(gq.y), bflo(gq.z), bfhi(gq.z), bflo(gq.w), bfhi(gq.w)};
-                    float r[8];
-#pragma unroll
-                    for (int c = 0; c < 8; ++c) r[c] = o[a][c] * rstd * silu_f(gg[c]);
-                    v4u w; w.x = pk2(r[0], r[1]); w.y = pk2(r[2], r[3]); w.z = pk2(r[4], r[5]); w.w = pk2(r[6], r[7]);
-                    *(GAS v4u*)(CAT + (tok0 + i) * D + h * DH + dv0) = w; }
+                const float qd = pwl[132 + (CHK - i_in)]; bf16x8 qs[4];
+#pragma unroll
+                for (int ks = 0; ks < 4; ++ks) qs[ks] = __builtin_bit_cast(bf16x8, scale_pk8(__builtin_bit_cast(v4u, qf[ks]), qd));
+#pragma unroll
+                for (int nt = 0; nt < 8; ++nt)
+#pragma unroll
+                    for (int ks = 0; ks < 4; ++ks) o[nt] = __builtin_amdgcn_mfma_f32_16x16x32_bf16(tr_frag(Ki, lane, 32 * ks + 8 * g4, 32 * ks + 8 * g4 + 4, nt), qs[ks], o[nt], 0, 0, 0);
+            }
+            {
+                float ss = 0.f;
+#pragma unroll
+                for (int nt = 0; nt < 8; ++nt) ss += (o[nt].x * o[nt].x + o[nt].y * o[nt].y) + (o[nt].z * o[nt].z + o[nt].w * o[nt].w);
+                ss += __shfl_xor(ss, 16); ss += __shfl_xor(ss, 32);
+                const float rstd = rsqrtf(ss * (1.f / DH) + EPS);
+                const bf16* gp = P + (tok0 + i_in) * INW + 3 * RW + h * DH + 4 * g4;
+                bf16* op = CAT + (tok0 + i_in) * D + h * DH + 4 * g4;
+#pragma unroll
+                for (int nt = 0; nt < 8; ++nt) { const v2u gq = *(const GAS v2u*)(gp + 16 * nt);
+                    v2u w; w.x = pk2(o[nt].x * rstd * silu_f(bflo(gq.x)), o[nt].y * rstd * silu_f(bfhi(gq.x))); w.y = pk2(o[nt].z * rstd * silu_f(bflo(gq.y)), o[nt].w * rstd * silu_f(bfhi(gq.y)));
+                    *(GAS v2u*)(op + 16 * nt) = w; }
             }
             __syncthreads();
         }
+      }
         if (BOTH(PH_RETOUT)) GRID_BAR();
     }
 
     if (IN(PH_GEMM_OUT)) {
+      for (int rep_ = 0; rep_ < REPS(PH_GEMM_OUT); ++rep_) {
         __syncthreads();
         pg8::Gemm g{CAT, WOUT_T, M, D, D}; pg8::StaticOrder S; S.init(M, D, G, bx);
         pg8::EpiRes E{x, out, D, MODF + 2 * D, NMOD};
         pg8::gemm_phase<pg8::EpiRes, pg8::StaticOrder, true, true>(lds, g, S, E);
+      }
         if (BOTH(PH_GEMM_OUT)) GRID_BAR();
     }
 
     if (IN(PH_NORM2)) {
+      for (int rep_ = 0; rep_ < REPS(PH_NORM2); ++rep_) {
         __syncthreads();
         LAS float* mulT = (LAS float*)lds; LAS float* addT = (LAS float*)(lds + 2 * D * 4);
         for (int i = tid; i < 2 * D; i += NTHR) { const int r = i / D, k = i % D;
             mulT[i] = args.in[IN_G2][k] * (1.f + MODF[(size_t)r * NMOD + 4 * D + k]); addT[i] = MODF[(size_t)r * NMOD + 3 * D + k]; }
         __syncthreads();
         for (int m = gw; m < M; m += NGW) { const int b = m >> 13; norm_row_bf16(out + (size_t)m * D, XN + (size_t)m * D, mulT + b * D, addT + b * D, lane); }
+      }
         if (BOTH(PH_NORM2)) GRID_BAR();
     }
 
     if (IN(PH_GEMM_UP)) {
+      for (int rep_ = 0; rep_ < REPS(PH_GEMM_UP); ++rep_) {
         __syncthreads();
         pg8::Gemm g{XN, WUP_T, M, NUP, D}; pg8::StaticOrder S; S.init(M, NUP, G, bx);
         pg8::EpiBf16R E{UA, DFF, DFF, (size_t)(WS_UB - WS_UA) / 2, COS, SIN, 0, 0, 0, 1.f};
         pg8::gemm_phase<pg8::EpiBf16R, pg8::StaticOrder, true, true>(lds, g, S, E);
+      }
         if (BOTH(PH_GEMM_UP)) GRID_BAR();
     }
 
     if (IN(PH_GATE)) {
+      for (int rep_ = 0; rep_ < REPS(PH_GATE); ++rep_) {
         const float* fw = args.in[IN_FCW]; const float* fb = args.in[IN_FCB];
         for (int idx = gtid; idx < M * (DFF / 8); idx += NGT) {
             const int n = idx / (DFF / 8), c8 = idx % (DFF / 8), grow = (n & (SEQ - 1)) >> 6;
@@ -694,14 +717,17 @@
             v4u w; w.x = pk2(o[0], o[1]); w.y = pk2(o[2], o[3]); w.z = pk2(o[4], o[5]); w.w = pk2(o[6], o[7]);
             *(GAS v4u*)(UB + off) = w;
         }
+      }
         if (BOTH(PH_GATE)) GRID_BAR();
     }
 
     if (IN(PH_GEMM_DN)) {
+      for (int rep_ = 0; rep_ < REPS(PH_GEMM_DN); ++rep_) {
         __syncthreads();
         pg8::Gemm g{UB, WDN_T, M, D, DFF}; pg8::StaticOrder S; S.init(M, D, G, bx);
         pg8::EpiRes E{out, out, D, MODF + 5 * D, NMOD};
         pg8::gemm_phase<pg8::EpiRes, pg8::StaticOrder, true, true>(lds, g, S, E);
+      }
         if (BOTH(PH_GEMM_DN)) GRID_BAR();
     }
 
```

Measured after the change: 2.144 ms. 17.5% less time.
